# Performance work log

Hardware: AMD Instinct MI355X
Metric: run time of the kernel (lower is better)

The kernel has to match this reference:

```python
"""One inference step (2 trunk layers) of a hybrid decoder: interleaved GLA (layer 0) / HGRN2 (layer 1) token mixers,
each layer wrapped in a macaron pair of half-step SwiGLU FFNs, followed by a gated per-layer input embedding.
Pre-RMSNorm before every sub-layer, plain residual adds, one final RMSNorm.

Inputs:
  x_prompt   (BATCH, SEQ, D_MODEL)          new sequences, positions 0..SEQ-1, zero initial state
  x_sample   (DEC_BATCH, DEC_SEQ, D_MODEL)  new tokens at positions PAST_LEN..PAST_LEN+DEC_SEQ-1
  state_gla  (N_GLA, DEC_BATCH, GLA_HEADS, GLA_DK, GLA_DV)      GLA recurrent matrix state per GLA layer
  state_hgrn (N_HGRN, DEC_BATCH, HGRN_HEADS, HGRN_DF, HGRN_DI)  HGRN2 expanded state per HGRN2 layer
  p_prompt   (DEPTH, BATCH, SEQ, PLE_DIM), p_sample (DEPTH, DEC_BATCH, DEC_SEQ, PLE_DIM)  per-layer input embeddings
  then all weights.
Returns the tuple
  (y_prompt        (BATCH, SEQ, D_MODEL),
   y_sample        (DEC_BATCH, DEC_SEQ, D_MODEL),
   new_gla_prompt  (N_GLA, BATCH, GLA_HEADS, GLA_DK, GLA_DV),
   new_gla_sample  (N_GLA, DEC_BATCH, GLA_HEADS, GLA_DK, GLA_DV),
   new_hgrn_prompt (N_HGRN, BATCH, HGRN_HEADS, HGRN_DF, HGRN_DI),
   new_hgrn_sample (N_HGRN, DEC_BATCH, HGRN_HEADS, HGRN_DF, HGRN_DI))
"""
import jax, jax.numpy as jnp
from jax import lax
import numpy as np

D_MODEL = 1024
BATCH = 8
SEQ = 2048
DEPTH = 2
DEC_BATCH = 128
DEC_SEQ = 4

N_MIXERS = 2
N_GLA = (DEPTH + 1) // 2
N_HGRN = DEPTH // 2
CHUNK = 64
GLA_HEADS = 4
GLA_KEY_DIM = D_MODEL // 2
GLA_VAL_DIM = D_MODEL
GLA_DK = GLA_KEY_DIM // GLA_HEADS
GLA_DV = GLA_VAL_DIM // GLA_HEADS
GLA_GATE_RANK = 16
GLA_GATE_NORM = 16.0
HGRN_EXPAND = 128
HGRN_HEADS = D_MODEL // HGRN_EXPAND
HGRN_F_DIM = D_MODEL
HGRN_I_DIM = D_MODEL
HGRN_DF = HGRN_F_DIM // HGRN_HEADS
HGRN_DI = HGRN_I_DIM // HGRN_HEADS
D_FF = 2816
PLE_DIM = 256
RMS_EPS = 1e-6


def rms_norm(x, w):
    xf = x.astype(jnp.float32)
    y = xf * lax.rsqrt(jnp.mean(xf * xf, axis=-1, keepdims=True) + RMS_EPS)
    return (y * w.astype(jnp.float32)).astype(x.dtype)


def swiglu(h, w_gu, w_down):
    gate, up = jnp.split(h @ w_gu, 2, axis=-1)
    return (jax.nn.silu(gate) * up) @ w_down


def chunked_gated_linear_recurrence(q, k, v, g, s0, scale):
    '''S_t = diag(exp(g_t)) S_{t-1} + k_t^T v_t ; o_t = scale * q_t S_t  (per-token, inclusive of t).
    q, k, g: (B, T, H, K); v: (B, T, H, V); s0: (B, H, K, V). Chunks of length c are a blocking
    device only: intra-chunk terms use the exact masked pairwise decay, so every token reads
    exactly the state after its own update. Returns o (B, T, H, V) and final state (B, H, K, V).'''
    B, T, H, K = q.shape
    V = v.shape[-1]
    c = min(CHUNK, T)
    n = -(-T // c)
    pad = n * c - T
    f32 = jnp.float32
    q, k, v, g = (a.astype(f32) for a in (q, k, v, g))
    if pad:
        pw = ((0, 0), (0, pad), (0, 0), (0, 0))
        q, k, v, g = (jnp.pad(a, pw) for a in (q, k, v, g))
    to_chunks = lambda a: jnp.moveaxis(a.reshape(B, n, c, H, a.shape[-1]), 1, 0)
    mask = jnp.tril(jnp.ones((c, c), dtype=bool))[None, :, :, None, None]

    def step(S, inp):
        qc, kc, vc, gc = inp
        b = jnp.cumsum(gc, axis=1)
        rel = b[:, :, None] - b[:, None, :]
        decay = jnp.exp(jnp.where(mask, rel, -jnp.inf))
        attn = jnp.einsum('bthk,bshk,btshk->bhts', qc, kc, decay) * scale
        o_intra = jnp.einsum('bhts,bshv->bthv', attn, vc)
        o_inter = jnp.einsum('bthk,bhkv->bthv', qc * jnp.exp(b), S) * scale
        b_last = b[:, -1]
        k_dec = kc * jnp.exp(b_last[:, None] - b)
        S_new = S * jnp.exp(b_last)[..., None] + jnp.einsum('bshk,bshv->bhkv', k_dec, vc)
        return S_new, o_intra + o_inter

    S, o = lax.scan(step, s0.astype(f32), (to_chunks(q), to_chunks(k), to_chunks(v), to_chunks(g)))
    o = jnp.moveaxis(o, 0, 1).reshape(B, n * c, H, V)[:, :T]
    return o, S.astype(s0.dtype)


def gla_mixer(u, w_in, w_gk_up, b_gk, gn, w_out, s0):
    B, T, _ = u.shape
    z = u @ w_in
    cuts = np.cumsum([GLA_KEY_DIM, GLA_KEY_DIM, GLA_VAL_DIM, GLA_VAL_DIM]).tolist()
    q, k, v, g, r = jnp.split(z, cuts, axis=-1)
    gk = jax.nn.log_sigmoid((r @ w_gk_up + b_gk).astype(jnp.float32)) / GLA_GATE_NORM
    heads = lambda a, d: a.reshape(B, T, GLA_HEADS, d)
    o, s = chunked_gated_linear_recurrence(heads(q, GLA_DK), heads(k, GLA_DK), heads(v, GLA_DV),
                                           heads(gk, GLA_DK), s0, GLA_DK ** -0.5)
    o = rms_norm(o.astype(u.dtype), gn) * jax.nn.silu(heads(g, GLA_DV))
    return o.reshape(B, T, GLA_VAL_DIM) @ w_out, s


def hgrn2_mixer(u, w_in, gn, w_out, lb, s0):
    B, T, _ = u.shape
    z = u @ w_in
    cuts = [HGRN_F_DIM, 2 * HGRN_F_DIM, 2 * HGRN_F_DIM + HGRN_I_DIM]
    q, f, i, g = jnp.split(z, cuts, axis=-1)
    q = jax.nn.silu(q)
    f = f.astype(jnp.float32)
    log_f = jnp.logaddexp(jnp.log(lb), jnp.log1p(-lb) + jax.nn.log_sigmoid(f))
    k = (1.0 - lb) * jax.nn.sigmoid(-f)
    heads = lambda a, d: a.reshape(B, T, HGRN_HEADS, d)
    o, s = chunked_gated_linear_recurrence(heads(q, HGRN_DF), heads(k, HGRN_DF), heads(i, HGRN_DI),
                                           heads(log_f, HGRN_DF), s0, 1.0)
    o = rms_norm(o.astype(u.dtype), gn) * jax.nn.silu(heads(g, HGRN_DI))
    return o.reshape(B, T, HGRN_I_DIM) @ w_out, s


def trunk(x, p, st_gla, st_hgrn, ffn1_norm, ffn1_w_gu, ffn1_w_down, mix_norm,
          gla_w_in, gla_w_gk_up, gla_b_gk, gla_gn, gla_w_out,
          hgrn_w_in, hgrn_gn, hgrn_w_out, hgrn_lower_bounds,
          ffn2_norm, ffn2_w_gu, ffn2_w_down, ple_norm, ple_w_gate, ple_w_proj, final_norm):
    lbs = jax.nn.softmax(hgrn_lower_bounds.astype(jnp.float32), axis=0)
    lbs = jnp.cumsum(lbs, axis=0) - lbs[0]
    new_gla, new_hgrn = [], []
    h = x
    for li in range(DEPTH):
        h = h + 0.5 * swiglu(rms_norm(h, ffn1_norm[li]), ffn1_w_gu[li], ffn1_w_down[li])
        u = rms_norm(h, mix_norm[li])
        j = li // N_MIXERS
        if li % N_MIXERS == 0:
            m, s = gla_mixer(u, gla_w_in[j], gla_w_gk_up[j], gla_b_gk[j], gla_gn[j], gla_w_out[j], st_gla[j])
            new_gla.append(s)
        else:
            m, s = hgrn2_mixer(u, hgrn_w_in[j], hgrn_gn[j], hgrn_w_out[j], lbs[li], st_hgrn[j])
            new_hgrn.append(s)
        h = h + m
        h = h + 0.5 * swiglu(rms_norm(h, ffn2_norm[li]), ffn2_w_gu[li], ffn2_w_down[li])
        gate = jax.nn.sigmoid(rms_norm(h, ple_norm[li]) @ ple_w_gate[li])
        h = h + gate * (p[li] @ ple_w_proj[li])
    return rms_norm(h, final_norm), jnp.stack(new_gla), jnp.stack(new_hgrn)


def setup_inputs(seed: int = 0) -> dict:
    key = jax.random.key(seed)
    ks = iter(jax.random.split(key, 40))
    nrm = lambda shape, scale: jax.random.normal(next(ks), shape, jnp.float32) * scale
    gain = lambda shape: 1.0 + nrm(shape, 0.02)
    D = D_MODEL
    gla_in_w = 2 * GLA_KEY_DIM + 2 * GLA_VAL_DIM + GLA_GATE_RANK
    hgrn_in_w = 2 * HGRN_F_DIM + 2 * HGRN_I_DIM
    return {
        'x_prompt': nrm((BATCH, SEQ, D), 1.0),
        'x_sample': nrm((DEC_BATCH, DEC_SEQ, D), 1.0),
        'state_gla': nrm((N_GLA, DEC_BATCH, GLA_HEADS, GLA_DK, GLA_DV), 0.5),
        'state_hgrn': nrm((N_HGRN, DEC_BATCH, HGRN_HEADS, HGRN_DF, HGRN_DI), 0.5),
        'p_prompt': nrm((DEPTH, BATCH, SEQ, PLE_DIM), 1.0),
        'p_sample': nrm((DEPTH, DEC_BATCH, DEC_SEQ, PLE_DIM), 1.0),
        'ffn1_norm': gain((DEPTH, D)),
        'ffn1_w_gu': nrm((DEPTH, D, 2 * D_FF), D ** -0.5),
        'ffn1_w_down': nrm((DEPTH, D_FF, D), D_FF ** -0.5),
        'mix_norm': gain((DEPTH, D)),
        'gla_w_in': nrm((N_GLA, D, gla_in_w), D ** -0.5),
        'gla_w_gk_up': nrm((N_GLA, GLA_GATE_RANK, GLA_KEY_DIM), GLA_GATE_RANK ** -0.5),
        'gla_b_gk': nrm((N_GLA, GLA_KEY_DIM), 0.1),
        'gla_gn': gain((N_GLA, GLA_DV)),
        'gla_w_out': nrm((N_GLA, GLA_VAL_DIM, D), GLA_VAL_DIM ** -0.5),
        'hgrn_w_in': nrm((N_HGRN, D, hgrn_in_w), D ** -0.5),
        'hgrn_gn': gain((N_HGRN, HGRN_DI)),
        'hgrn_w_out': nrm((N_HGRN, HGRN_I_DIM, D), HGRN_I_DIM ** -0.5),
        'hgrn_lower_bounds': nrm((DEPTH, HGRN_F_DIM), 0.1),
        'ffn2_norm': gain((DEPTH, D)),
        'ffn2_w_gu': nrm((DEPTH, D, 2 * D_FF), D ** -0.5),
        'ffn2_w_down': nrm((DEPTH, D_FF, D), D_FF ** -0.5),
        'ple_norm': gain((DEPTH, D)),
        'ple_w_gate': nrm((DEPTH, D, D), D ** -0.5),
        'ple_w_proj': nrm((DEPTH, PLE_DIM, D), PLE_DIM ** -0.5),
        'final_norm': gain((D,)),
    }


def reference(x_prompt, x_sample, state_gla, state_hgrn, p_prompt, p_sample,
              ffn1_norm, ffn1_w_gu, ffn1_w_down, mix_norm,
              gla_w_in, gla_w_gk_up, gla_b_gk, gla_gn, gla_w_out,
              hgrn_w_in, hgrn_gn, hgrn_w_out, hgrn_lower_bounds,
              ffn2_norm, ffn2_w_gu, ffn2_w_down, ple_norm, ple_w_gate, ple_w_proj, final_norm):
    weights = (ffn1_norm, ffn1_w_gu, ffn1_w_down, mix_norm,
               gla_w_in, gla_w_gk_up, gla_b_gk, gla_gn, gla_w_out,
               hgrn_w_in, hgrn_gn, hgrn_w_out, hgrn_lower_bounds,
               ffn2_norm, ffn2_w_gu, ffn2_w_down, ple_norm, ple_w_gate, ple_w_proj, final_norm)
    bp = x_prompt.shape[0]
    zero_gla = jnp.zeros((N_GLA, bp, GLA_HEADS, GLA_DK, GLA_DV), jnp.float32)
    zero_hgrn = jnp.zeros((N_HGRN, bp, HGRN_HEADS, HGRN_DF, HGRN_DI), jnp.float32)
    y_prompt, gla_prompt, hgrn_prompt = trunk(x_prompt, p_prompt, zero_gla, zero_hgrn, *weights)
    y_sample, gla_sample, hgrn_sample = trunk(x_sample, p_sample, state_gla, state_hgrn, *weights)
    return (y_prompt, y_sample, gla_prompt, gla_sample, hgrn_prompt, hgrn_sample)
```

## Files before the change

kernel.hip:

```cpp
#include <hip/hip_runtime.h>
#include <cstdio>
#include <cstdint>
#ifndef MK_N_LAUNCHES
#define MK_N_LAUNCHES 1
#endif
#ifndef PROBE_MODE
#define PROBE_MODE 0
#endif
#ifndef EXTRA_SYNCS
#define EXTRA_SYNCS 0
#endif
namespace pg8 {
#define PG8_LAS __attribute__((address_space(3)))
typedef unsigned short bf16_t;
typedef short bf16x8 __attribute__((ext_vector_type(8)));
typedef float f32x4 __attribute__((ext_vector_type(4)));
typedef unsigned u32x4 __attribute__((ext_vector_type(4)));
constexpr int BM = 256, BK = 64, HALF = 128, HTB = HALF * BK * 2  , STAGE_BYTES = 8 * HTB, NXCD = 8, WGM = 8;

__host__ __device__ __forceinline__ int lds_byte(int r, int c) { const int st = (r >> 4) * 2 + (c >> 5), rr = r & 15, cc = c & 31, ob = rr * 64 + cc * 2; return st * 1024 + (ob ^ (((ob >> 9) & 1) << 5)); }
__host__ __device__ __forceinline__ void stage_rc(int b, int& R, int& C) { const int st = b / 1024, sb = b % 1024, swz = sb ^ (((sb >> 9) & 1) << 5); R = (st >> 1) * 16 + swz / 64; C = (st & 1) * 32 + (swz % 64) / 2; }
__host__ __device__ __forceinline__ int perm32(int rho) { const int n = rho >> 4, i = rho & 15; return 8 * (i >> 2) + 4 * n + (i & 3); }

struct Unit { int pm, pn; };
struct Gemm { const bf16_t* A; const bf16_t* Bt; int M, N, K; };

struct StaticOrder {
    int nM, nN, nwg, G, c;
    __host__ __device__ void init(int M, int N, int G_, int c_) { nM = M / BM; nN = N / BM; nwg = nM * nN; G = G_; c = c_; }
    __host__ __device__ bool next(int i, Unit& u) const {
        const long L = (long)i * G + c; if (L >= nwg) return false;
        int wgid = (int)L; { const int q = nwg / NXCD, r = nwg % NXCD, xcd = wgid % NXCD, off = wgid / NXCD; wgid = (xcd < r ? xcd * (q + 1) : r * (q + 1) + (xcd - r) * q) + off; }
        const int nig = WGM * nN, gid = wgid / nig, fm = gid * WGM, gsz = (nM - fm) < WGM ? (nM - fm) : WGM;
        u.pm = fm + ((wgid % nig) % gsz); u.pn = (wgid % nig) / gsz; return true;
    }
    __device__ __forceinline__ void a_ready(const Unit&) const {}
    __device__ __forceinline__ void done(const Unit&) const {}
};

__device__ __forceinline__ unsigned cvt_pk_bf16(float lo, float hi) { unsigned r; asm volatile("v_cvt_pk_bf16_f32 %0, %1, %2" : "=v"(r) : "v"(lo), "v"(hi)); return r; }
typedef float f32x2 __attribute__((ext_vector_type(2)));
typedef unsigned u32x2 __attribute__((ext_vector_type(2)));
__device__ __forceinline__ float row_scale(const float* rs, int row) {
    const f32x4* p = (const f32x4*)(rs + (size_t)row * 16);
    const f32x4 a = p[0], b = p[1], c = p[2], d = p[3];
    const float s = ((a[0] + a[1]) + (a[2] + a[3])) + ((b[0] + b[1]) + (b[2] + b[3])) + ((c[0] + c[1]) + (c[2] + c[3])) + ((d[0] + d[1]) + (d[2] + d[3]));
    return rsqrtf(s * (1.0f / 1024.0f) + 1e-6f);
}
__device__ __forceinline__ float sigm(float x) { return __builtin_amdgcn_rcpf(1.0f + __expf(-x)); }
struct EpiSwiglu {
    static constexpr bool PERM = true, AFTER_DRAIN = false;
    bf16_t* O; int ldc; const float* rs;
    __device__ __forceinline__ void operator()(const f32x4 (&acc)[2][2][4][2], const Unit& u, int wr, int wc, int fr_, int fq_) const {
        int ln_ = fr_ + 16 * fq_; asm volatile("" : "+v"(ln_)); const int fr = ln_ & 15, fq = ln_ >> 4;
        const int row0 = u.pm * BM + wr * 64 + fr, col0 = u.pn * HALF + wc * 32 + 8 * fq;
#pragma unroll
        for (int ai = 0; ai < 2; ++ai)
#pragma unroll
            for (int m = 0; m < 4; ++m) { const int row = row0 + ai * HALF + m * 16; const float s = row_scale(rs, row);
                float o[8];
#pragma unroll
                for (int n = 0; n < 2; ++n)
#pragma unroll
                    for (int i = 0; i < 4; ++i) { const float g = acc[ai][0][m][n][i] * s, up = acc[ai][1][m][n][i] * s; o[n * 4 + i] = g * sigm(g) * up; }
                u32x4 w; w.x = cvt_pk_bf16(o[0], o[1]); w.y = cvt_pk_bf16(o[2], o[3]); w.z = cvt_pk_bf16(o[4], o[5]); w.w = cvt_pk_bf16(o[6], o[7]);
                *(u32x4*)(O + (size_t)row * ldc + col0) = w; }
    }
};
struct EpiZ {
    static constexpr bool PERM = true, AFTER_DRAIN = false;
    bf16_t* Z; int ldz; const float* rs; float* R; int r_tile;
    __device__ __forceinline__ void operator()(const f32x4 (&acc)[2][2][4][2], const Unit& u, int wr, int wc, int fr_, int fq_) const {
        int ln_ = fr_ + 16 * fq_; asm volatile("" : "+v"(ln_)); const int fr = ln_ & 15, fq = ln_ >> 4;
        const int row0 = u.pm * BM + wr * 64 + fr, col0 = u.pn * BM + wc * 32 + 8 * fq;
        if (u.pn == r_tile) {
            if (wc == 0 && fq < 2) {
#pragma unroll
                for (int ai = 0; ai < 2; ++ai)
#pragma unroll
                    for (int m = 0; m < 4; ++m) { const int row = row0 + ai * HALF + m * 16; const float s = row_scale(rs, row);
#pragma unroll
                        for (int n = 0; n < 2; ++n) *(f32x4*)(R + (size_t)row * 16 + 8 * fq + 4 * n) = acc[ai][0][m][n] * s; }
            }
            return;
        }
#pragma unroll
        for (int ai = 0; ai < 2; ++ai)
#pragma unroll
            for (int m = 0; m < 4; ++m) { const int row = row0 + ai * HALF + m * 16; const float s = row_scale(rs, row);
#pragma unroll
                for (int bj = 0; bj < 2; ++bj) { const f32x4 v0 = acc[ai][bj][m][0] * s, v1 = acc[ai][bj][m][1] * s;
                    u32x4 w; w.x = cvt_pk_bf16(v0[0], v0[1]); w.y = cvt_pk_bf16(v0[2], v0[3]); w.z = cvt_pk_bf16(v1[0], v1[1]); w.w = cvt_pk_bf16(v1[2], v1[3]);
                    *(u32x4*)(Z + (size_t)row * ldz + col0 + bj * HALF) = w; } }
    }
};
struct EpiResid {
    static constexpr bool PERM = false, AFTER_DRAIN = false;
    float* h; bf16_t* hb; float* rs_out; float alpha;
    __device__ __forceinline__ void operator()(const f32x4 (&acc)[2][2][4][2], const Unit& u, int wr, int wc, int fr_, int fq_) const {
        int ln_ = fr_ + 16 * fq_; asm volatile("" : "+v"(ln_)); const int fr = ln_ & 15, fq = ln_ >> 4;
        const int row0 = u.pm * BM + wr * 64 + fr, col0 = u.pn * BM + wc * 32 + 4 * fq;
#pragma unroll
        for (int ai = 0; ai < 2; ++ai)
#pragma unroll
            for (int m = 0; m < 4; ++m) { const int row = row0 + ai * HALF + m * 16; float ss = 0.f;
#pragma unroll
                for (int bj = 0; bj < 2; ++bj)
#pragma unroll
                    for (int n = 0; n < 2; ++n) { const size_t off = (size_t)row * 1024 + col0 + bj * HALF + n * 16;
                        const f32x4 o = *(const f32x4*)(h + off) + acc[ai][bj][m][n] * alpha; *(f32x4*)(h + off) = o;
                        ss += (o[0] * o[0] + o[1] * o[1]) + (o[2] * o[2] + o[3] * o[3]);
                        u32x2 w; w.x = cvt_pk_bf16(o[0], o[1]); w.y = cvt_pk_bf16(o[2], o[3]); *(u32x2*)(hb + off) = w; }
                ss += __shfl_xor(ss, 16); ss += __shfl_xor(ss, 32);
                if (fq == 0) rs_out[(size_t)row * 16 + u.pn * 4 + wc] = ss; }
    }
};
struct EpiStoreF32 {
    static constexpr bool PERM = false, AFTER_DRAIN = false;
    float* O;
    __device__ __forceinline__ void operator()(const f32x4 (&acc)[2][2][4][2], const Unit& u, int wr, int wc, int fr_, int fq_) const {
        int ln_ = fr_ + 16 * fq_; asm volatile("" : "+v"(ln_)); const int fr = ln_ & 15, fq = ln_ >> 4;
        const int row0 = u.pm * BM + wr * 64 + fr, col0 = u.pn * BM + wc * 32 + 4 * fq;
#pragma unroll
        for (int ai = 0; ai < 2; ++ai)
#pragma unroll
            for (int m = 0; m < 4; ++m)
#pragma unroll
                for (int bj = 0; bj < 2; ++bj)
#pragma unroll
                    for (int n = 0; n < 2; ++n) *(f32x4*)(O + (size_t)(row0 + ai * HALF + m * 16) * 1024 + col0 + bj * HALF + n * 16) = acc[ai][bj][m][n];
    }
};
struct EpiPle {
    static constexpr bool PERM = false, AFTER_DRAIN = false;
    float* h; bf16_t* hb; const float* rs_in; float* rs_out; const float* pp;
    __device__ __forceinline__ void operator()(const f32x4 (&acc)[2][2][4][2], const Unit& u, int wr, int wc, int fr_, int fq_) const {
        int ln_ = fr_ + 16 * fq_; asm volatile("" : "+v"(ln_)); const int fr = ln_ & 15, fq = ln_ >> 4;
        const int row0 = u.pm * BM + wr * 64 + fr, col0 = u.pn * BM + wc * 32 + 4 * fq;
#pragma unroll
        for (int ai = 0; ai < 2; ++ai)
#pragma unroll
            for (int m = 0; m < 4; ++m) { const int row = row0 + ai * HALF + m * 16; const float s = row_scale(rs_in, row); float ss = 0.f;
#pragma unroll
                for (int bj = 0; bj < 2; ++bj)
#pragma unroll
                    for (int n = 0; n < 2; ++n) { const size_t off = (size_t)row * 1024 + col0 + bj * HALF + n * 16;
                        const f32x4 a = acc[ai][bj][m][n] * s, p = *(const f32x4*)(pp + off); f32x4 o = *(const f32x4*)(h + off);
                        o[0] += sigm(a[0]) * p[0]; o[1] += sigm(a[1]) * p[1]; o[2] += sigm(a[2]) * p[2]; o[3] += sigm(a[3]) * p[3];
                        *(f32x4*)(h + off) = o; ss += (o[0] * o[0] + o[1] * o[1]) + (o[2] * o[2] + o[3] * o[3]);
                        u32x2 w; w.x = cvt_pk_bf16(o[0], o[1]); w.y = cvt_pk_bf16(o[2], o[3]); *(u32x2*)(hb + off) = w; }
                ss += __shfl_xor(ss, 16); ss += __shfl_xor(ss, 32);
                if (fq == 0) rs_out[(size_t)row * 16 + u.pn * 4 + wc] = ss; }
    }
};
template <class Epi, class Sched, bool ALIGN_EPI = false, bool SP2 = false>
__device__ __forceinline__ void gemm_phase(PG8_LAS unsigned char* lds, const Gemm g, const Sched& S, const Epi& E, const int tid) {
    const int wid = __builtin_amdgcn_readfirstlane(tid >> 6), lane = tid & 63, wr = wid >> 2, wc = wid & 3, fr = lane & 15, fq = lane >> 4;
    const int K = g.K, nt = K / BK;
    unsigned voffA[2], voffB[2];
#pragma unroll
    for (int i = 0; i < 2; ++i) { int R, C; stage_rc(tid * 16 + i * 8192, R, C); const int Rb = Epi::PERM ? ((R & ~31) + perm32(R & 31)) : R;
        voffA[i] = (unsigned)(R * K + C) * 2u; voffB[i] = (unsigned)(Rb * K + C) * 2u; }
    const size_t kstep = (size_t)(BK * 2);
    const size_t hstep = (size_t)HALF * K * 2;
    const size_t tstep = 2 * hstep;
    const unsigned ldsw = (unsigned)wid * 1024u;
    const int aoff = lds_byte(wr * 64 + fr, fq * 8), boff = lds_byte(wc * 32 + fr, fq * 8);
#define PG8_SA(b, h) (((b) * 2 + (h)) * HTB)
#define PG8_SB(b, h) ((4 + (b) * 2 + (h)) * HTB)
#define PG8_STAGE(bufoff, gbase, voff) do { _Pragma("unroll") for (int _i = 0; _i < 2; ++_i) \
        __builtin_amdgcn_global_load_lds((const unsigned*)((const char*)(gbase) + (voff)[_i]), (PG8_LAS unsigned*)(lds + (bufoff) + ldsw + _i * 8192), 16, 0, 0); } while (0)
#define PG8_LDA(dst, b, h) do { _Pragma("unroll") for (int m = 0; m < 4; ++m) _Pragma("unroll") for (int k = 0; k < 2; ++k) dst[m][k] = *(const PG8_LAS bf16x8*)(lds + PG8_SA(b, h) + aoff + m * 2048 + k * 1024); } while (0)
#define PG8_LDB(dst, b, h) do { _Pragma("unroll") for (int n = 0; n < 2; ++n) _Pragma("unroll") for (int k = 0; k < 2; ++k) dst[n][k] = *(const PG8_LAS bf16x8*)(lds + PG8_SB(b, h) + boff + n * 2048 + k * 1024); } while (0)
#define PG8_MMA(ai, bj, At, Bt) do { __builtin_amdgcn_s_setprio(1); _Pragma("unroll") for (int m = 0; m < 4; ++m) _Pragma("unroll") for (int n = 0; n < 2; ++n) _Pragma("unroll") for (int k = 0; k < 2; ++k) \
        acc[ai][bj][m][n] = __builtin_amdgcn_mfma_f32_16x16x32_bf16(Bt[n][k], At[m][k], acc[ai][bj][m][n], 0, 0, 0); __builtin_amdgcn_s_setprio(0); } while (0)
#define PG8_WAIT_V(n) asm volatile("s_waitcnt vmcnt(" #n ")" ::: "memory")
#define PG8_WAIT_L(n) asm volatile("s_waitcnt lgkmcnt(" #n ")" ::: "memory")
#define PG8_BAR __builtin_amdgcn_s_barrier()
#define PG8_SCHED __builtin_amdgcn_sched_barrier(0)
    Unit cur, nxt; int ui = 0;
    if (!S.next(0, cur)) return;
    f32x4 acc[2][2][4][2];
#pragma unroll
    for (int a = 0; a < 2; ++a)
#pragma unroll
        for (int b = 0; b < 2; ++b)
#pragma unroll
            for (int m = 0; m < 4; ++m)
#pragma unroll
                for (int n = 0; n < 2; ++n) acc[a][b][m][n] = (f32x4){0.f, 0.f, 0.f, 0.f};
    bf16x8 At[4][2], B0[2][2], B1[2][2];
    const char* cA = (const char*)g.A + (size_t)cur.pm * tstep; const char* cB = (const char*)g.Bt + (size_t)cur.pn * tstep;
    S.a_ready(cur);
    if constexpr (SP2) {
        PG8_STAGE(PG8_SB(0, 0), cB, voffB); PG8_STAGE(PG8_SB(0, 1), cB + hstep, voffB); PG8_STAGE(PG8_SA(0, 0), cA, voffA); PG8_STAGE(PG8_SA(0, 1), cA + hstep, voffA);
        if (wr == 1) PG8_BAR;
        PG8_WAIT_V(2); PG8_BAR;
        PG8_STAGE(PG8_SB(1, 0), cB + kstep, voffB); PG8_STAGE(PG8_SA(1, 0), cA + kstep, voffA); PG8_STAGE(PG8_SB(1, 1), cB + hstep + kstep, voffB);
        PG8_WAIT_V(6); PG8_BAR;
    } else {
        PG8_STAGE(PG8_SB(0, 0), cB, voffB); PG8_STAGE(PG8_SA(0, 0), cA, voffA); PG8_STAGE(PG8_SB(0, 1), cB + hstep, voffB); PG8_STAGE(PG8_SA(0, 1), cA + hstep, voffA);
        if (wr == 1) PG8_BAR;
        PG8_WAIT_V(4); PG8_BAR;
        PG8_STAGE(PG8_SB(1, 0), cB + kstep, voffB); PG8_STAGE(PG8_SA(1, 0), cA + kstep, voffA); PG8_STAGE(PG8_SB(1, 1), cB + hstep + kstep, voffB);
        PG8_WAIT_V(6); PG8_BAR;
    }
    for (;;) {
        const bool has_next = S.next(ui + 1, nxt);
        const char* nA = has_next ? (const char*)g.A + (size_t)nxt.pm * tstep : cA; const char* nB = has_next ? (const char*)g.Bt + (size_t)nxt.pn * tstep : cB;
        for (int t = 0; t < nt; t += 2) {
            const bool last = (t == nt - 2);
            const char* a1 = cA + (size_t)(t + 1) * kstep;
            const char* a2 = last ? nA : cA + (size_t)(t + 2) * kstep; const char* b2 = last ? nB : cB + (size_t)(t + 2) * kstep;
            const char* a3 = a2 + kstep; const char* b3 = b2 + kstep;
            if (last && has_next) S.a_ready(nxt);
            if constexpr (SP2) {
            PG8_LDB(B0, 0, 0); PG8_LDB(B1, 0, 1); PG8_SCHED; PG8_LDA(At, 0, 0); PG8_STAGE(PG8_SA(1, 1), a1 + hstep, voffA);
            PG8_WAIT_V(8); PG8_WAIT_L(0); PG8_BAR; PG8_MMA(0, 0, At, B0); PG8_MMA(0, 1, At, B1); PG8_BAR; PG8_SCHED;
            PG8_LDA(At, 0, 1); PG8_STAGE(PG8_SB(0, 0), b2, voffB); PG8_STAGE(PG8_SB(0, 1), b2 + hstep, voffB); PG8_STAGE(PG8_SA(0, 0), a2, voffA);
            PG8_WAIT_V(8); PG8_WAIT_L(0); PG8_BAR; PG8_MMA(1, 0, At, B0); PG8_MMA(1, 1, At, B1); PG8_BAR; PG8_SCHED;
            PG8_LDB(B0, 1, 0); PG8_LDB(B1, 1, 1); PG8_SCHED; PG8_LDA(At, 1, 0); PG8_STAGE(PG8_SA(0, 1), a2 + hstep, voffA);
            PG8_WAIT_V(8); PG8_WAIT_L(0); PG8_BAR; PG8_MMA(0, 0, At, B0); PG8_MMA(0, 1, At, B1); PG8_BAR; PG8_SCHED;
            PG8_LDA(At, 1, 1); PG8_STAGE(PG8_SB(1, 0), b3, voffB); PG8_STAGE(PG8_SB(1, 1), b3 + hstep, voffB); PG8_STAGE(PG8_SA(1, 0), a3, voffA);
            PG8_WAIT_V(8); PG8_WAIT_L(0); PG8_BAR; PG8_MMA(1, 0, At, B0); PG8_MMA(1, 1, At, B1); PG8_BAR; PG8_SCHED;
            } else {
            PG8_LDB(B0, 0, 0); PG8_SCHED; PG8_LDA(At, 0, 0); PG8_STAGE(PG8_SA(1, 1), a1 + hstep, voffA);
            PG8_WAIT_L(8); PG8_BAR; PG8_WAIT_L(0); PG8_MMA(0, 0, At, B0); PG8_BAR; PG8_SCHED;
            PG8_LDB(B1, 0, 1); PG8_STAGE(PG8_SB(0, 0), b2, voffB);
            PG8_BAR; PG8_WAIT_L(0); PG8_MMA(0, 1, At, B1); PG8_BAR;
            PG8_LDA(At, 0, 1); PG8_STAGE(PG8_SA(0, 0), a2, voffA);
            PG8_BAR; PG8_WAIT_L(0); PG8_MMA(1, 0, At, B0); PG8_BAR; PG8_SCHED;
            PG8_STAGE(PG8_SB(0, 1), b2 + hstep, voffB);
            PG8_WAIT_V(6); PG8_BAR; PG8_MMA(1, 1, At, B1); PG8_BAR;
            PG8_LDB(B0, 1, 0); PG8_SCHED; PG8_LDA(At, 1, 0); PG8_STAGE(PG8_SA(0, 1), a2 + hstep, voffA);
            PG8_WAIT_L(8); PG8_BAR; PG8_WAIT_L(0); PG8_MMA(0, 0, At, B0); PG8_BAR; PG8_SCHED;
            PG8_LDB(B1, 1, 1); PG8_STAGE(PG8_SB(1, 0), b3, voffB);
            PG8_BAR; PG8_WAIT_L(0); PG8_MMA(0, 1, At, B1); PG8_BAR;
            PG8_LDA(At, 1, 1); PG8_STAGE(PG8_SA(1, 0), a3, voffA);
            PG8_BAR; PG8_WAIT_L(0); PG8_MMA(1, 0, At, B0); PG8_BAR; PG8_SCHED;
            PG8_STAGE(PG8_SB(1, 1), b3 + hstep, voffB);
            PG8_WAIT_V(6); PG8_BAR; PG8_MMA(1, 1, At, B1); PG8_BAR;
            }
        }
        if constexpr (ALIGN_EPI) { if (wr == 0) PG8_BAR; }
        if constexpr (!Epi::AFTER_DRAIN) { E(acc, cur, wr, wc, fr, fq); S.done(cur); }
        if (!has_next) break;
#pragma unroll
        for (int a = 0; a < 2; ++a)
#pragma unroll
            for (int b = 0; b < 2; ++b)
#pragma unroll
                for (int m = 0; m < 4; ++m)
#pragma unroll
                    for (int n = 0; n < 2; ++n) acc[a][b][m][n] = (f32x4){0.f, 0.f, 0.f, 0.f};
        cur = nxt; cA = nA; cB = nB; ++ui;
        if constexpr (ALIGN_EPI) { if (wr == 1) PG8_BAR; }
    }
    PG8_WAIT_V(0);
    if constexpr (!ALIGN_EPI) { if (wr == 0) PG8_BAR; }
    PG8_BAR;
    if constexpr (Epi::AFTER_DRAIN) { E.fused(acc, cur, wr, wc, fr, fq, lds, wid, lane); S.done(cur); }
#undef PG8_SA
#undef PG8_SB
#undef PG8_STAGE
#undef PG8_LDA
#undef PG8_LDB
#undef PG8_MMA
#undef PG8_WAIT_V
#undef PG8_WAIT_L
#undef PG8_BAR
#undef PG8_SCHED
}
}
#include <hip/hip_cooperative_groups.h>
namespace cg = cooperative_groups;
#define LAS __attribute__((address_space(3)))
typedef unsigned short bf16;
typedef float f32x4 __attribute__((ext_vector_type(4)));
typedef short bf16x8 __attribute__((ext_vector_type(8)));
typedef unsigned v4u __attribute__((ext_vector_type(4)));
typedef unsigned v2u __attribute__((ext_vector_type(2)));
constexpr int D = 1024, NPR = 16384, NSM = 512, M = NPR + NSM, SEQ = 2048, NB = 8, DB = 128, FF = 2816, PLE = 256, NCH = 32;
constexpr int NWAVES = 8, LDS_BYTES = 147456, NPH = 22;
constexpr size_t WGU_SZ = (size_t)5632 * 1024 * 2, WDN_SZ = (size_t)1024 * 2816 * 2, WSQ_SZ = (size_t)1024 * 1024 * 2, WPP_SZ = (size_t)1024 * 256 * 2;
constexpr size_t OFF_WGU = 0, OFF_WDN = OFF_WGU + 4 * WGU_SZ, OFF_WGIN = OFF_WDN + 4 * WDN_SZ, OFF_WHIN = OFF_WGIN + (size_t)3328 * 1024 * 2,
    OFF_WOUT = OFF_WHIN + (size_t)4096 * 1024 * 2, OFF_WPG = OFF_WOUT + 2 * WSQ_SZ, OFF_WPP = OFF_WPG + 2 * WSQ_SZ, OFF_HB = OFF_WPP + 2 * WPP_SZ;
constexpr size_t HB_SZ = (size_t)M * 1024 * 2;
constexpr size_t OFF_BIG = OFF_HB + 2 * HB_SZ, OFF_PB = OFF_BIG + (size_t)M * 4096 * 2, PB_SZ = (size_t)M * 256 * 2, OFF_AB = OFF_PB + 2 * PB_SZ,
    OFF_DB = OFF_AB + (size_t)2048 * 4096 * 2, OFF_RS = OFF_DB + (size_t)2048 * 128 * 4, RS_SZ = (size_t)M * 16 * 4, OFF_R = OFF_RS + 2 * RS_SZ, WS_END = OFF_R + RS_SZ, OFF_CTL = WS_END, CTL_BYTES = 16384, WS_TOTAL = OFF_CTL + CTL_BYTES;
constexpr size_t OUT_YS = (size_t)NPR * D, OUT_GP = (size_t)M * D, OUT_GS = OUT_GP + 1048576, OUT_HP = OUT_GS + 16777216, OUT_HS = OUT_HP + 1048576, OUT_END = OUT_HS + 16777216;

__device__ __forceinline__ float bf2f(unsigned short u) { return __uint_as_float((unsigned)u << 16); }
__device__ __forceinline__ float bflo(unsigned u) { return __uint_as_float(u << 16); }
__device__ __forceinline__ float bfhi(unsigned u) { return __uint_as_float(u & 0xffff0000u); }
__device__ __forceinline__ unsigned pk2(float lo, float hi) { return pg8::cvt_pk_bf16(lo, hi); }
__device__ __forceinline__ float sigm(float x) { return __builtin_amdgcn_rcpf(1.0f + __expf(-x)); }
__device__ __forceinline__ float logsig(float x) { return fminf(x, 0.f) - __logf(1.0f + __expf(-fabsf(x))); }
__device__ __forceinline__ float wave_sum(float v) {
#pragma unroll
    for (int o = 1; o < 64; o <<= 1) v += __shfl_xor(v, o);
    return v;
}
#define LDS_WAIT() asm volatile("s_waitcnt lgkmcnt(0)" ::: "memory")

__device__ __forceinline__ void tr_item(const float* W, int Nsrc, int K, bf16* WT, const float* sk, int item, int nblk, int mode, int nvalid, LAS float* scr, int lane) {
    const int kb = item / nblk, nb = item % nblk, k0 = 64 * kb, n0 = 32 * nb;
    int src0 = n0, valid = 32;
    if (mode == 1) { const int pn = n0 >> 8, within = n0 & 255, half = within >> 7, j = within & 127; src0 = half * FF + 128 * pn + j; }
    if (mode == 2) { valid = nvalid - n0; valid = valid < 0 ? 0 : (valid > 32 ? 32 : valid); }
    const int c = lane & 31;
#pragma unroll
    for (int i = 0; i < 32; ++i) { const int kk = 2 * i + (lane >> 5); float v = 0.f; if (c < valid) v = W[(size_t)(k0 + kk) * Nsrc + src0 + c]; if (sk) v *= sk[k0 + kk]; scr[kk * 33 + c] = v; }
    LDS_WAIT();
    const int ch = lane & 7;
#pragma unroll
    for (int j = 0; j < 4; ++j) { const int n = (lane >> 3) + 8 * j; const LAS float* s = scr + (8 * ch) * 33 + n;
        v4u o; o.x = pk2(s[0 * 33], s[1 * 33]); o.y = pk2(s[2 * 33], s[3 * 33]); o.z = pk2(s[4 * 33], s[5 * 33]); o.w = pk2(s[6 * 33], s[7 * 33]);
        *(v4u*)(WT + (size_t)(n0 + n) * K + k0 + 8 * ch) = o; }
    LDS_WAIT();
}
struct Args { const float* in[26]; float* out; unsigned char* ws; int ph_lo, ph_hi; };
typedef const Args __attribute__((address_space(4))) CArgs;

__device__ __forceinline__ void prologue(CArgs* a, unsigned char* ws, float* outp, LAS unsigned char* lds, int tid, int bid, int G) {
    const int lane = tid & 63, wave = tid >> 6;
    LAS float* scr = (LAS float*)(lds + wave * 16384);
    const int gw = bid * NWAVES + wave, NGW = G * NWAVES;
    constexpr int I_GU = 16 * 176, I_DN = 44 * 32, I_GIN = 16 * 104, I_HIN = 16 * 128, I_SQ = 16 * 32, I_PP = 4 * 32;
    constexpr int NITEMS = 4 * I_GU + 4 * I_DN + I_GIN + I_HIN + 4 * I_SQ + 2 * I_PP;
    for (int it = gw; it < NITEMS; it += NGW) {
        int r = it;
        if (r < 4 * I_GU) { const int q = r / I_GU, li = q >> 1, f = q & 1; r -= q * I_GU;
            tr_item((f ? a->in[20] : a->in[7]) + (size_t)li * 1024 * 5632, 5632, 1024, (bf16*)(ws + OFF_WGU + q * WGU_SZ), (f ? a->in[19] : a->in[6]) + li * 1024, r, 176, 1, 0, scr, lane); continue; }
        r -= 4 * I_GU;
        if (r < 4 * I_DN) { const int q = r / I_DN, li = q >> 1, f = q & 1; r -= q * I_DN;
            tr_item((f ? a->in[21] : a->in[8]) + (size_t)li * 2816 * 1024, 1024, 2816, (bf16*)(ws + OFF_WDN + q * WDN_SZ), nullptr, r, 32, 0, 0, scr, lane); continue; }
        r -= 4 * I_DN;
        if (r < I_GIN) { tr_item(a->in[10], 3088, 1024, (bf16*)(ws + OFF_WGIN), a->in[9], r, 104, 2, 3088, scr, lane); continue; }
        r -= I_GIN;
        if (r < I_HIN) { tr_item(a->in[15], 4096, 1024, (bf16*)(ws + OFF_WHIN), a->in[9] + 1024, r, 128, 0, 0, scr, lane); continue; }
        r -= I_HIN;
        if (r < I_SQ) { tr_item(a->in[14], 1024, 1024, (bf16*)(ws + OFF_WOUT), nullptr, r, 32, 0, 0, scr, lane); continue; }
        r -= I_SQ;
        if (r < I_SQ) { tr_item(a->in[17], 1024, 1024, (bf16*)(ws + OFF_WOUT + WSQ_SZ), nullptr, r, 32, 0, 0, scr, lane); continue; }
        r -= I_SQ;
        if (r < 2 * I_SQ) { const int li = r / I_SQ; r -= li * I_SQ;
            tr_item(a->in[23] + (size_t)li * 1024 * 1024, 1024, 1024, (bf16*)(ws + OFF_WPG + li * WSQ_SZ), a->in[22] + li * 1024, r, 32, 0, 0, scr, lane); continue; }
        r -= 2 * I_SQ;
        { const int li = r / I_PP; r -= li * I_PP;
            tr_item(a->in[24] + (size_t)li * 256 * 1024, 1024, 256, (bf16*)(ws + OFF_WPP + li * WPP_SZ), nullptr, r, 32, 0, 0, scr, lane); }
    }
    bf16* hb = (bf16*)(ws + OFF_HB); float* rs = (float*)(ws + OFF_RS);
    for (int m = gw; m < M; m += NGW) {
        const float* xr = m < NPR ? a->in[0] + (size_t)m * D : a->in[1] + (size_t)(m - NPR) * D;
        float ss = 0.f;
#pragma unroll
        for (int j = 0; j < 4; ++j) { const f32x4 v = *((const f32x4*)xr + lane + 64 * j); ss += (v[0] * v[0] + v[1] * v[1]) + (v[2] * v[2] + v[3] * v[3]);
            *((f32x4*)(outp + (size_t)m * D) + lane + 64 * j) = v; v2u w; w.x = pk2(v[0], v[1]); w.y = pk2(v[2], v[3]); *((v2u*)(hb + (size_t)m * D) + lane + 64 * j) = w; }
        ss = wave_sum(ss);
        if (lane < 16) rs[(size_t)m * 16 + lane] = lane == 0 ? ss : 0.f;
    }
    const int gt = bid * (NWAVES * 64) + tid, NGT = G * NWAVES * 64;
    for (int e = gt; e < 2 * M * 32; e += NGT) { const int li = e / (M * 32), rem = e % (M * 32), m = rem >> 5, c8 = (rem & 31) * 8;
        const float* src = m < NPR ? a->in[4] + ((size_t)li * NPR + m) * 256 + c8 : a->in[5] + ((size_t)li * NSM + (m - NPR)) * 256 + c8;
        const f32x4 v0 = *(const f32x4*)src, v1 = *(const f32x4*)(src + 4);
        v4u w; w.x = pk2(v0[0], v0[1]); w.y = pk2(v0[2], v0[3]); w.z = pk2(v1[0], v1[1]); w.w = pk2(v1[2], v1[3]);
        *(v4u*)((bf16*)(ws + OFF_PB + li * PB_SZ) + (size_t)m * 256 + c8) = w; }
}
template <bool HG> struct MX {
    static constexpr int H = HG ? 8 : 4, DV = HG ? 128 : 256, LDZ = HG ? 4096 : 3328, KC = HG ? 1024 : 512, VC = HG ? 2048 : 1024, GC = HG ? 3072 : 2048, VR = DV / 64, NVG = DV / 16, NVR = DV / 64;
    static constexpr float scale = HG ? 1.0f : 0.08838834764831845f;
};
template <bool HG> __device__ __forceinline__ void prep_phase(LAS unsigned char* lds, bf16* Z, const float* R, const float* wup, const float* bgk, const float* lowb, bf16* AB, float* DBUF, int tid, int bid, int G) {
    typedef MX<HG> C; constexpr int H = C::H, DV = C::DV, LDZ = C::LDZ, KC = C::KC, VC = C::VC, VR = C::VR, VP = DV + 8, QP = 136;
    LAS float* gl = (LAS float*)lds; LAS float* segs = (LAS float*)(lds + 32768);
    LAS bf16* qe_s = (LAS bf16*)(lds + 34816); LAS bf16* kn_s = (LAS bf16*)(lds + 52224); LAS bf16* kd_s = (LAS bf16*)(lds + 69632); LAS bf16* v_s = (LAS bf16*)(lds + 87040);
    const int t = tid >> 3, cs = tid & 7, j0 = cs * 16, lane = tid & 63, w = tid >> 6;
    for (int unit = bid; unit < NB * H * NCH; unit += G) {
        const int n = unit % NCH, bh = unit / NCH, h = bh % H, b = bh / H;
        const size_t tok0 = (size_t)b * SEQ + 64 * n, m = tok0 + t;
        __syncthreads();
        float lbc[16];
        {
            float g[16];
            if constexpr (!HG) {
                f32x4 r4[4];
#pragma unroll
                for (int i = 0; i < 4; ++i) r4[i] = *(const f32x4*)(R + m * 16 + 4 * i);
#pragma unroll
                for (int q = 0; q < 4; ++q) { const f32x4 bv = *(const f32x4*)(bgk + h * 128 + j0 + 4 * q); g[4 * q] = bv[0]; g[4 * q + 1] = bv[1]; g[4 * q + 2] = bv[2]; g[4 * q + 3] = bv[3]; }
#pragma unroll
                for (int i = 0; i < 16; ++i) { const float ri = r4[i >> 2][i & 3]; const float* wp = wup + i * 512 + h * 128 + j0;
#pragma unroll
                    for (int q = 0; q < 4; ++q) { const f32x4 wv = *(const f32x4*)(wp + 4 * q); g[4 * q] += ri * wv[0]; g[4 * q + 1] += ri * wv[1]; g[4 * q + 2] += ri * wv[2]; g[4 * q + 3] += ri * wv[3]; } }
#pragma unroll
                for (int jj = 0; jj < 16; ++jj) { g[jj] = logsig(g[jj]) * (1.0f / 16.0f); lbc[jj] = 0.f; }
            } else {
                const v4u f0 = *(const v4u*)(Z + m * LDZ + KC + h * 128 + j0), f1 = *(const v4u*)(Z + m * LDZ + KC + h * 128 + j0 + 8);
                const unsigned fw[8] = {f0.x, f0.y, f0.z, f0.w, f1.x, f1.y, f1.z, f1.w};
#pragma unroll
                for (int jj = 0; jj < 16; ++jj) { const float f = (jj & 1) ? bfhi(fw[jj >> 1]) : bflo(fw[jj >> 1]);
                    const float x0 = lowb[h * 128 + j0 + jj], x1 = lowb[1024 + h * 128 + j0 + jj];
                    const float a = logsig(x1 - x0), b2 = logsig(x0 - x1) + logsig(f), mx = fmaxf(a, b2);
                    g[jj] = mx + __logf(1.0f + __expf(-fabsf(a - b2))); lbc[jj] = sigm(x0 - x1); }
            }
#pragma unroll
            for (int q = 0; q < 4; ++q) *(LAS f32x4*)(gl + t * 128 + j0 + 4 * q) = (f32x4){g[4 * q], g[4 * q + 1], g[4 * q + 2], g[4 * q + 3]};
        }
        __syncthreads();
        {
            const int j = tid & 127, sg = tid >> 7; float acc = 0.f;
#pragma unroll
            for (int i = 0; i < 16; ++i) { acc += gl[(16 * sg + i) * 128 + j]; gl[(16 * sg + i) * 128 + j] = acc; }
            segs[sg * 128 + j] = acc;
            __syncthreads();
            float off = 0.f;
            for (int s2 = 0; s2 < sg; ++s2) off += segs[s2 * 128 + j];
            if (sg) {
#pragma unroll
                for (int i = 0; i < 16; ++i) gl[(16 * sg + i) * 128 + j] += off; }
        }
        __syncthreads();
        {
            bf16* qp = Z + m * LDZ + h * 128 + j0; const bf16* kp = Z + m * LDZ + KC + h * 128 + j0;
            const v4u q0 = *(const v4u*)qp, q1 = *(const v4u*)(qp + 8), k0 = *(const v4u*)kp, k1 = *(const v4u*)(kp + 8);
            const unsigned qw[8] = {q0.x, q0.y, q0.z, q0.w, q1.x, q1.y, q1.z, q1.w}, kw[8] = {k0.x, k0.y, k0.z, k0.w, k1.x, k1.y, k1.z, k1.w};
            float bb[16], bl[16];
#pragma unroll
            for (int q = 0; q < 4; ++q) { const f32x4 x = *(const LAS f32x4*)(gl + t * 128 + j0 + 4 * q), y = *(const LAS f32x4*)(gl + 63 * 128 + j0 + 4 * q);
                bb[4 * q] = x[0]; bb[4 * q + 1] = x[1]; bb[4 * q + 2] = x[2]; bb[4 * q + 3] = x[3]; bl[4 * q] = y[0]; bl[4 * q + 1] = y[1]; bl[4 * q + 2] = y[2]; bl[4 * q + 3] = y[3]; }
            float qe[16], kn[16], kd[16];
#pragma unroll
            for (int jj = 0; jj < 16; ++jj) { float qv = (jj & 1) ? bfhi(qw[jj >> 1]) : bflo(qw[jj >> 1]); float kv = (jj & 1) ? bfhi(kw[jj >> 1]) : bflo(kw[jj >> 1]);
                if constexpr (HG) { qv = qv * sigm(qv); kv = lbc[jj] * sigm(-kv); }
                qe[jj] = qv * __expf(bb[jj]) * C::scale; kn[jj] = kv * __expf(-bb[jj]); kd[jj] = kv * __expf(bl[jj] - bb[jj]); }
            v4u o0, o1;
            o0.x = pk2(qe[0], qe[1]); o0.y = pk2(qe[2], qe[3]); o0.z = pk2(qe[4], qe[5]); o0.w = pk2(qe[6], qe[7]); o1.x = pk2(qe[8], qe[9]); o1.y = pk2(qe[10], qe[11]); o1.z = pk2(qe[12], qe[13]); o1.w = pk2(qe[14], qe[15]);
            *(v4u*)qp = o0; *(v4u*)(qp + 8) = o1; *(LAS v4u*)(qe_s + t * QP + j0) = o0; *(LAS v4u*)(qe_s + t * QP + j0 + 8) = o1;
            o0.x = pk2(kn[0], kn[1]); o0.y = pk2(kn[2], kn[3]); o0.z = pk2(kn[4], kn[5]); o0.w = pk2(kn[6], kn[7]); o1.x = pk2(kn[8], kn[9]); o1.y = pk2(kn[10], kn[11]); o1.z = pk2(kn[12], kn[13]); o1.w = pk2(kn[14], kn[15]);
            *(LAS v4u*)(kn_s + t * QP + j0) = o0; *(LAS v4u*)(kn_s + t * QP + j0 + 8) = o1;
            o0.x = pk2(kd[0], kd[1]); o0.y = pk2(kd[2], kd[3]); o0.z = pk2(kd[4], kd[5]); o0.w = pk2(kd[6], kd[7]); o1.x = pk2(kd[8], kd[9]); o1.y = pk2(kd[10], kd[11]); o1.z = pk2(kd[12], kd[13]); o1.w = pk2(kd[14], kd[15]);
            *(LAS v4u*)(kd_s + t * QP + j0) = o0; *(LAS v4u*)(kd_s + t * QP + j0 + 8) = o1;
            if (t == 63) {
#pragma unroll
                for (int q = 0; q < 4; ++q) *(f32x4*)(DBUF + (size_t)unit * 128 + j0 + 4 * q) = (f32x4){__expf(bl[4 * q]), __expf(bl[4 * q + 1]), __expf(bl[4 * q + 2]), __expf(bl[4 * q + 3])}; }
            const bf16* vp = Z + m * LDZ + VC + h * DV + cs * (DV / 8);
#pragma unroll
            for (int q = 0; q < DV / 64; ++q) *(LAS v4u*)(v_s + t * VP + cs * (DV / 8) + 8 * q) = *(const v4u*)(vp + 8 * q);
        }
        __syncthreads();
        {
            const int r = lane & 15, quad = lane >> 4, tb = w >> 1;
#pragma unroll
            for (int e = 0; e < 2; ++e) { const int sb = 2 * (w & 1) + e; f32x4 c = {0.f, 0.f, 0.f, 0.f};
                if (sb <= tb) {
#pragma unroll
                    for (int ks = 0; ks < 4; ++ks) { const bf16x8 av = *(const LAS bf16x8*)(kn_s + (16 * sb + r) * QP + 32 * ks + 8 * quad), bv = *(const LAS bf16x8*)(qe_s + (16 * tb + r) * QP + 32 * ks + 8 * quad);
                        c = __builtin_amdgcn_mfma_f32_16x16x32_bf16(av, bv, c, 0, 0, 0); } }
                const int tc = 16 * tb + r, s0 = 16 * sb + 4 * quad;
                v2u o; o.x = pk2(s0 <= tc ? c[0] : 0.f, s0 + 1 <= tc ? c[1] : 0.f); o.y = pk2(s0 + 2 <= tc ? c[2] : 0.f, s0 + 3 <= tc ? c[3] : 0.f);
                *(v2u*)(AB + (size_t)unit * 4096 + tc * 64 + s0) = o; }
        }
        {
            const int j = tid >> 2, sq = tid & 3; unsigned pw[8];
#pragma unroll
            for (int i = 0; i < 8; ++i) pw[i] = (unsigned)kd_s[(16 * sq + 2 * i) * QP + j] | ((unsigned)kd_s[(16 * sq + 2 * i + 1) * QP + j] << 16);
            bf16* dst = Z + (tok0 + (j >> 1)) * LDZ + KC + h * 128 + (j & 1) * 64 + 16 * sq;
            *(v4u*)dst = (v4u){pw[0], pw[1], pw[2], pw[3]}; *(v4u*)(dst + 8) = (v4u){pw[4], pw[5], pw[6], pw[7]};
        }
        for (int c = tid; c < DV * 4; c += NWAVES * 64) { const int v = c >> 2, sq = c & 3; unsigned pw[8];
#pragma unroll
            for (int i = 0; i < 8; ++i) pw[i] = (unsigned)v_s[(16 * sq + 2 * i) * VP + v] | ((unsigned)v_s[(16 * sq + 2 * i + 1) * VP + v] << 16);
            bf16* dst = Z + (tok0 + v / VR) * LDZ + VC + h * DV + (v % VR) * 64 + 16 * sq;
            *(v4u*)dst = (v4u){pw[0], pw[1], pw[2], pw[3]}; *(v4u*)(dst + 8) = (v4u){pw[4], pw[5], pw[6], pw[7]}; }
    }
}
template <bool HG> __device__ __forceinline__ void scan_stream(const bf16* Z, const bf16* AB, const float* DBUF, bf16* O, float* Sout, int sid, int lane) {
    typedef MX<HG> C; constexpr int H = C::H, DV = C::DV, LDZ = C::LDZ, KC = C::KC, VC = C::VC, VR = C::VR, NVG = C::NVG;
    const int vg = sid % NVG, bh = sid / NVG, h = bh % H, b = bh / H, r = lane & 15, quad = lane >> 4;
    f32x4 S[8];
#pragma unroll
    for (int i = 0; i < 8; ++i) S[i] = (f32x4){0.f, 0.f, 0.f, 0.f};
    const int v = 16 * vg + r;
    for (int n = 0; n < NCH; ++n) {
        const int unit = bh * NCH + n; const size_t tok0 = (size_t)b * SEQ + 64 * n;
        const bf16* vtp = Z + (tok0 + v / VR) * LDZ + VC + h * DV + (v % VR) * 64 + 8 * quad;
        const bf16x8 vb0 = *(const bf16x8*)vtp, vb1 = *(const bf16x8*)(vtp + 32);
        v2u qlo[4][4], qhi[4][4]; bf16x8 af[4][2], kf[8][2]; f32x4 dv[8];
#pragma unroll
        for (int tb = 0; tb < 4; ++tb) { const bf16* qp = Z + (tok0 + 16 * tb + r) * LDZ + h * 128 + 4 * quad;
#pragma unroll
            for (int ks = 0; ks < 4; ++ks) { qlo[tb][ks] = *(const v2u*)(qp + 32 * ks); qhi[tb][ks] = *(const v2u*)(qp + 32 * ks + 16); }
            const bf16* ap = AB + (size_t)unit * 4096 + (16 * tb + r) * 64 + 8 * quad;
            af[tb][0] = *(const bf16x8*)ap; af[tb][1] = *(const bf16x8*)(ap + 32); }
        __builtin_amdgcn_sched_barrier(0);
        bf16x8 sb[4];
#pragma unroll
        for (int ks = 0; ks < 4; ++ks) { v4u p; p.x = pk2(S[2 * ks][0], S[2 * ks][1]); p.y = pk2(S[2 * ks][2], S[2 * ks][3]); p.z = pk2(S[2 * ks + 1][0], S[2 * ks + 1][1]); p.w = pk2(S[2 * ks + 1][2], S[2 * ks + 1][3]);
            sb[ks] = __builtin_bit_cast(bf16x8, p); }
        f32x4 o[4];
#pragma unroll
        for (int tb = 0; tb < 4; ++tb) { o[tb] = (f32x4){0.f, 0.f, 0.f, 0.f};
#pragma unroll
            for (int ks = 0; ks < 4; ++ks)
                o[tb] = __builtin_amdgcn_mfma_f32_16x16x32_bf16(__builtin_bit_cast(bf16x8, ((v4u){qlo[tb][ks].x, qlo[tb][ks].y, qhi[tb][ks].x, qhi[tb][ks].y})), sb[ks], o[tb], 0, 0, 0);
            o[tb] = __builtin_amdgcn_mfma_f32_16x16x32_bf16(af[tb][0], vb0, o[tb], 0, 0, 0);
            o[tb] = __builtin_amdgcn_mfma_f32_16x16x32_bf16(af[tb][1], vb1, o[tb], 0, 0, 0); }
        __builtin_amdgcn_sched_barrier(0);
#pragma unroll
        for (int kb = 0; kb < 8; ++kb) { const int k = 16 * kb + r; const bf16* kp = Z + (tok0 + (k >> 1)) * LDZ + KC + h * 128 + (k & 1) * 64 + 8 * quad;
            kf[kb][0] = *(const bf16x8*)kp; kf[kb][1] = *(const bf16x8*)(kp + 32); }
#pragma unroll
        for (int kb = 0; kb < 8; ++kb) dv[kb] = *(const f32x4*)(DBUF + (size_t)unit * 128 + 16 * kb + 4 * quad);
        __builtin_amdgcn_sched_barrier(0);
#pragma unroll
        for (int tb = 0; tb < 4; ++tb) { bf16* op = O + (tok0 + 16 * tb + 4 * quad) * 1024 + h * DV + 16 * vg + r;
            const unsigned p01 = pk2(o[tb][0], o[tb][1]), p23 = pk2(o[tb][2], o[tb][3]);
            op[0] = (bf16)(p01 & 0xffffu); op[1024] = (bf16)(p01 >> 16); op[2048] = (bf16)(p23 & 0xffffu); op[3072] = (bf16)(p23 >> 16); }
#pragma unroll
        for (int kb = 0; kb < 8; ++kb) { S[kb] = S[kb] * dv[kb];
            S[kb] = __builtin_amdgcn_mfma_f32_16x16x32_bf16(kf[kb][0], vb0, S[kb], 0, 0, 0);
            S[kb] = __builtin_amdgcn_mfma_f32_16x16x32_bf16(kf[kb][1], vb1, S[kb], 0, 0, 0); }
    }
#pragma unroll
    for (int kb = 0; kb < 8; ++kb)
#pragma unroll
        for (int j = 0; j < 4; ++j) Sout[((size_t)bh * 128 + 16 * kb + 4 * quad + j) * DV + v] = S[kb][j];
}
template <bool HG> __device__ __forceinline__ void sample_unit(LAS float* wl, const bf16* Z, const float* R, const float* wup, const float* bgk, const float* lowb, const float* S0, float* Sout, bf16* O, int u, int lane) {
    typedef MX<HG> C; constexpr int H = C::H, DV = C::DV, LDZ = C::LDZ, KC = C::KC, VC = C::VC, NVR = C::NVR;
    const int vr = u % NVR, bh = u / NVR, h = bh % H, b = bh / H; const size_t m0 = (size_t)NPR + 4 * b;
    float pa[10];
#pragma unroll
    for (int i = 0; i < 10; ++i) pa[i] = 0.f;
#pragma unroll
    for (int kk = 0; kk < 2; ++kk) { const int k = lane + 64 * kk, hk = h * 128 + k; float g[4], q[4], kv[4];
#pragma unroll
        for (int t = 0; t < 4; ++t) { const bf16* zr = Z + (m0 + t) * LDZ; q[t] = bf2f(zr[hk]); const float kz = bf2f(zr[KC + hk]);
            if constexpr (!HG) { float x = bgk[hk];
#pragma unroll
                for (int i = 0; i < 16; ++i) x += R[(m0 + t) * 16 + i] * wup[i * 512 + hk];
                g[t] = logsig(x) * (1.0f / 16.0f); kv[t] = kz;
            } else { const float x0 = lowb[hk], x1 = lowb[1024 + hk]; const float a = logsig(x1 - x0), b2 = logsig(x0 - x1) + logsig(kz), mx = fmaxf(a, b2);
                g[t] = mx + __logf(1.0f + __expf(-fabsf(a - b2))); kv[t] = sigm(x0 - x1) * sigm(-kz); q[t] = q[t] * sigm(q[t]); } }
        float bb[4]; bb[0] = g[0]; bb[1] = bb[0] + g[1]; bb[2] = bb[1] + g[2]; bb[3] = bb[2] + g[3];
        float qe[4], kn[4];
#pragma unroll
        for (int t = 0; t < 4; ++t) { qe[t] = q[t] * __expf(bb[t]) * C::scale; kn[t] = kv[t] * __expf(-bb[t]); wl[k * 12 + t] = qe[t]; wl[k * 12 + 4 + t] = kv[t] * __expf(bb[3] - bb[t]); }
        wl[k * 12 + 8] = __expf(bb[3]);
        int idx = 0;
#pragma unroll
        for (int t = 0; t < 4; ++t)
#pragma unroll
            for (int s = 0; s <= t; ++s) pa[idx++] += qe[t] * kn[s];
    }
#pragma unroll
    for (int i = 0; i < 10; ++i) pa[i] = wave_sum(pa[i]);
    float vv[4], o[4];
#pragma unroll
    for (int s = 0; s < 4; ++s) vv[s] = bf2f(Z[(m0 + s) * LDZ + VC + h * DV + 64 * vr + lane]);
    { int idx = 0;
#pragma unroll
        for (int t = 0; t < 4; ++t) { o[t] = 0.f;
#pragma unroll
            for (int s = 0; s <= t; ++s) o[t] += pa[idx++] * vv[s]; } }
    LDS_WAIT();
    const float* sp = S0 + ((size_t)bh * 128) * DV + 64 * vr + lane; float* dp = Sout + ((size_t)bh * 128) * DV + 64 * vr + lane;
#pragma unroll 8
    for (int k = 0; k < 128; ++k) { const float s0 = sp[(size_t)k * DV]; const f32x4 q4 = *(const LAS f32x4*)(wl + k * 12), k4 = *(const LAS f32x4*)(wl + k * 12 + 4); const float d = wl[k * 12 + 8];
        o[0] += q4[0] * s0; o[1] += q4[1] * s0; o[2] += q4[2] * s0; o[3] += q4[3] * s0;
        dp[(size_t)k * DV] = d * s0 + ((k4[0] * vv[0] + k4[1] * vv[1]) + (k4[2] * vv[2] + k4[3] * vv[3])); }
#pragma unroll
    for (int t = 0; t < 4; ++t) O[(m0 + t) * 1024 + h * DV + 64 * vr + lane] = (bf16)(pk2(o[t], 0.f) & 0xffffu);
    LDS_WAIT();
}
template <bool HG> __device__ __forceinline__ void gate_phase(const bf16* Z, bf16* O, const float* gn, int gw, int ngw, int lane) {
    typedef MX<HG> C; constexpr int H = C::H, DV = C::DV, LDZ = C::LDZ, GC = C::GC, E = DV / 64;
    for (int task = gw; task < M * H; task += ngw) { const int m = task / H, h = task % H;
        bf16* op = O + (size_t)m * 1024 + h * DV + E * lane; const bf16* gp = Z + (size_t)m * LDZ + GC + h * DV + E * lane;
        float x[E], g[E];
        if constexpr (E == 4) { const v2u xo = *(const v2u*)op, go = *(const v2u*)gp; x[0] = bflo(xo.x); x[1] = bfhi(xo.x); x[2] = bflo(xo.y); x[3] = bfhi(xo.y); g[0] = bflo(go.x); g[1] = bfhi(go.x); g[2] = bflo(go.y); g[3] = bfhi(go.y); }
        else { const unsigned xo = *(const unsigned*)op, go = *(const unsigned*)gp; x[0] = bflo(xo); x[1] = bfhi(xo); g[0] = bflo(go); g[1] = bfhi(go); }
        float ss = 0.f;
#pragma unroll
        for (int e = 0; e < E; ++e) ss += x[e] * x[e];
        ss = wave_sum(ss); const float rinv = rsqrtf(ss * (1.0f / DV) + 1e-6f);
        float y[E];
#pragma unroll
        for (int e = 0; e < E; ++e) y[e] = x[e] * rinv * gn[E * lane + e] * (g[e] * sigm(g[e]));
        if constexpr (E == 4) { v2u w; w.x = pk2(y[0], y[1]); w.y = pk2(y[2], y[3]); *(v2u*)op = w; } else { *(unsigned*)op = pk2(y[0], y[1]); }
    }
}
template <int NKS> __device__ __forceinline__ void mini_acc(f32x4 (&acc)[2][4], const bf16* ap, size_t lda, const bf16* bp, size_t ldb) {
#pragma unroll
    for (int c = 0; c < NKS; c += 4) {
        bf16x8 af[4][2], bfr[4][4];
#pragma unroll
        for (int ks = 0; ks < 4; ++ks) if (c + ks < NKS) {
#pragma unroll
            for (int rb = 0; rb < 2; ++rb) af[ks][rb] = *(const bf16x8*)(ap + (size_t)(16 * rb) * lda + 32 * (c + ks));
#pragma unroll
            for (int cb = 0; cb < 4; ++cb) bfr[ks][cb] = *(const bf16x8*)(bp + (size_t)(16 * cb) * ldb + 32 * (c + ks)); }
        __builtin_amdgcn_sched_barrier(0);
#pragma unroll
        for (int ks = 0; ks < 4; ++ks) if (c + ks < NKS) {
#pragma unroll
            for (int rb = 0; rb < 2; ++rb)
#pragma unroll
                for (int cb = 0; cb < 4; ++cb) acc[rb][cb] = __builtin_amdgcn_mfma_f32_16x16x32_bf16(bfr[ks][cb], af[ks][rb], acc[rb][cb], 0, 0, 0); }
        __builtin_amdgcn_sched_barrier(0);
    }
}
template <int MODE, int K> __device__ __forceinline__ void mini_gemm(LAS unsigned char* lds, const bf16* A, const bf16* Bt, const bf16* A2, const bf16* Bt2, float* h, bf16* hb_out, const float* rs_in, float* rs_out, float alpha, int tid, int bid, int G) {
    const int lane = tid & 63, w = tid >> 6, r = lane & 15, quad = lane >> 4;
    LAS float* P = (LAS float*)lds; LAS float* P2 = (LAS float*)(lds + 65536);
    for (int mt = bid; mt < 256; mt += G) {
        const int rt = mt >> 4, ct = mt & 15, row0 = NPR + 32 * rt, col0 = 64 * ct;
        f32x4 acc[2][4];
#pragma unroll
        for (int rb = 0; rb < 2; ++rb)
#pragma unroll
            for (int cb = 0; cb < 4; ++cb) acc[rb][cb] = (f32x4){0.f, 0.f, 0.f, 0.f};
        constexpr int KW = K / 8;
        mini_acc<KW / 32>(acc, A + (size_t)(row0 + r) * K + w * KW + 8 * quad, K, Bt + (size_t)(col0 + r) * K + w * KW + 8 * quad, K);
#pragma unroll
        for (int rb = 0; rb < 2; ++rb)
#pragma unroll
            for (int cb = 0; cb < 4; ++cb) *(LAS f32x4*)(P + (w * 32 + 16 * rb + r) * 64 + 16 * cb + 4 * quad) = acc[rb][cb];
        if constexpr (MODE == 1) {
#pragma unroll
            for (int rb = 0; rb < 2; ++rb)
#pragma unroll
                for (int cb = 0; cb < 4; ++cb) acc[rb][cb] = (f32x4){0.f, 0.f, 0.f, 0.f};
            mini_acc<1>(acc, A2 + (size_t)(row0 + r) * 256 + w * 32 + 8 * quad, 256, Bt2 + (size_t)(col0 + r) * 256 + w * 32 + 8 * quad, 256);
#pragma unroll
            for (int rb = 0; rb < 2; ++rb)
#pragma unroll
                for (int cb = 0; cb < 4; ++cb) *(LAS f32x4*)(P2 + (w * 32 + 16 * rb + r) * 64 + 16 * cb + 4 * quad) = acc[rb][cb];
        }
        __syncthreads();
        const int row = tid >> 4, c4 = (tid & 15) * 4; f32x4 v = {0.f, 0.f, 0.f, 0.f}, v2 = {0.f, 0.f, 0.f, 0.f};
#pragma unroll
        for (int ww = 0; ww < 8; ++ww) { v += *(const LAS f32x4*)(P + (ww * 32 + row) * 64 + c4); if constexpr (MODE == 1) v2 += *(const LAS f32x4*)(P2 + (ww * 32 + row) * 64 + c4); }
        const int grow = row0 + row; const size_t off = (size_t)grow * 1024 + col0 + c4;
        f32x4 o = *(const f32x4*)(h + off);
        if constexpr (MODE == 0) o += v * alpha;
        else { const float s = pg8::row_scale(rs_in, grow); o[0] += sigm(v[0] * s) * v2[0]; o[1] += sigm(v[1] * s) * v2[1]; o[2] += sigm(v[2] * s) * v2[2]; o[3] += sigm(v[3] * s) * v2[3]; }
        *(f32x4*)(h + off) = o; v2u pw; pw.x = pk2(o[0], o[1]); pw.y = pk2(o[2], o[3]); *(v2u*)(hb_out + off) = pw;
        float ss = (o[0] * o[0] + o[1] * o[1]) + (o[2] * o[2] + o[3] * o[3]);
        ss += __shfl_xor(ss, 1); ss += __shfl_xor(ss, 2); ss += __shfl_xor(ss, 4); ss += __shfl_xor(ss, 8);
        if ((tid & 15) == 0) rs_out[(size_t)grow * 16 + ct] = ss;
        __syncthreads();
    }
}
#define XB_TMO      128
#define XB_XCNT(j)  (256  + 64 * (j))
#define XB_XSUB(j)  (1280 + 64 * (j))
#define XB_XGEN(j)  (2304 + 64 * (j))
#define XB_TOP      3328
#define XB_TOPGEN   3392
#define XCD_BAR_WORDS 3456
#define XB_SPIN_CAP (1u << 18)

__device__ __forceinline__ unsigned xb_ld(unsigned* p)              { return __hip_atomic_load(p, __ATOMIC_RELAXED, __HIP_MEMORY_SCOPE_AGENT); }
__device__ __forceinline__ unsigned xb_add(unsigned* p, unsigned v) { return __hip_atomic_fetch_add(p, v, __ATOMIC_RELAXED, __HIP_MEMORY_SCOPE_AGENT); }
__device__ __forceinline__ unsigned xb_xcc_id() { return (unsigned)__builtin_amdgcn_s_getreg((3 << 11) | 20) & 0xFu; }
#define XB_SPIN(cond, bar) do { unsigned _sp = 0; while (cond) { __builtin_amdgcn_s_sleep(1); \
    if ((++_sp & 255u) == 0u) { if (xb_ld(&(bar)[XB_TMO])) break; if (_sp > XB_SPIN_CAP) { atomicAdd(&(bar)[XB_TMO], 1u); break; } } } } while (0)

struct XcdBarrier {
    unsigned* bar; unsigned x;
    volatile LAS unsigned* st;
};

__device__ __forceinline__ XcdBarrier xcd_barrier_post(unsigned* bar, volatile LAS unsigned* st) {
    XcdBarrier b; b.bar = bar; b.x = xb_xcc_id(); b.st = st;
    if (threadIdx.x == 0) (void)xb_add(&bar[XB_XCNT(b.x)], 1u);
    return b;
}
__device__ __forceinline__ void xcd_barrier_complete(unsigned* bar, unsigned x, unsigned& nloc, unsigned& nx) {
    const unsigned G = gridDim.x * gridDim.y * gridDim.z;
    unsigned sum, cnt, mine, sp = 0u;
    for (;;) {
        sum = 0u; cnt = 0u; mine = 0u;
#pragma unroll
        for (unsigned j = 0; j < 16; ++j) { const unsigned c = xb_ld(&bar[XB_XCNT(j)]); sum += c; cnt += (c > 0u) ? 1u : 0u; mine = (j == x) ? c : mine; }
        if (sum == G) break;
        __builtin_amdgcn_s_sleep(1);
        if ((++sp & 255u) == 0u) { if (xb_ld(&bar[XB_TMO])) break; if (sp > XB_SPIN_CAP) { atomicAdd(&bar[XB_TMO], 1u); break; } }
    }
    nloc = mine > 0u ? mine : 1u; nx = cnt > 0u ? cnt : 1u;
}

__device__ __forceinline__ void xcd_barrier(const XcdBarrier& b) {
    asm volatile("s_waitcnt vmcnt(0)" ::: "memory");
    __syncthreads();
    if (threadIdx.x == 0) {
        unsigned* bar = b.bar;
        __builtin_amdgcn_s_waitcnt(0);
        unsigned nloc = b.st[0], nx = b.st[1];
        if (nloc == 0u) { xcd_barrier_complete(bar, b.x, nloc, nx); b.st[0] = nloc; b.st[1] = nx; }
        const unsigned old = xb_add(&bar[XB_XSUB(b.x)], 1u);
        const unsigned gen = old / nloc;
        if (old + 1u == (gen + 1u) * nloc) {
            __builtin_amdgcn_fence(__ATOMIC_RELEASE, "agent");
            asm volatile("s_waitcnt vmcnt(0)" ::: "memory");
            const unsigned og = xb_add(&bar[XB_TOP], 1u);
            const unsigned tg = og / nx;
            if (og + 1u == (tg + 1u) * nx) xb_add(&bar[XB_TOPGEN], 1u);
            else XB_SPIN(xb_ld(&bar[XB_TOPGEN]) == tg, bar);
            __builtin_amdgcn_fence(__ATOMIC_ACQUIRE, "agent");
            xb_add(&bar[XB_XGEN(b.x)], 1u);
            asm volatile("s_waitcnt vmcnt(0)" ::: "memory");
        } else {
            XB_SPIN(xb_ld(&bar[XB_XGEN(b.x)]) == gen, bar);
            __builtin_amdgcn_fence(__ATOMIC_ACQUIRE, "agent");
            asm volatile("s_waitcnt vmcnt(0)" ::: "memory");
        }
    }
    __syncthreads();
}

#define MK_TID() int wave = wave_s; asm volatile("" : "+s"(wave)); unsigned ones_ = ~0u; asm volatile("" : "+s"(ones_)); \
    const int lane = (int)__builtin_amdgcn_mbcnt_hi(ones_, __builtin_amdgcn_mbcnt_lo(ones_, 0u)); const int tid = wave * 64 + lane; const int gw = bid * NWAVES + wave, NGW = G * NWAVES; (void)gw; (void)NGW; (void)tid; (void)lane
__global__ void __launch_bounds__(NWAVES * 64, 2) fwd_kernel(Args a) {
    extern __shared__ __attribute__((aligned(16))) unsigned char lds_raw[];
    LAS unsigned char* lds = (LAS unsigned char*)lds_raw;
    cg::grid_group grid = cg::this_grid();
    const int wave_s = __builtin_amdgcn_readfirstlane((int)threadIdx.x >> 6);
    volatile LAS unsigned* bst = (volatile LAS unsigned*)(lds + 131072 + 256);
    if (threadIdx.x < 2) bst[threadIdx.x] = 0u;
    __syncthreads();
    const XcdBarrier xbar = xcd_barrier_post((unsigned*)(a.ws + OFF_CTL), bst);
    const int ph_lo = a.ph_lo, ph_hi = a.ph_hi;
    for (int ph_ = ph_lo; ph_ < ph_hi; ++ph_) {
#if PROBE_MODE
      const int kk_ = (ph_ - 1) % 10; const bool mid_ = ph_ > 0 && ph_ < NPH - 1;
      const int nrep = (PROBE_MODE == 1 && ph_ == 0) || (PROBE_MODE == 2 && mid_ && (kk_ == 0 || kk_ == 7)) || (PROBE_MODE == 3 && mid_ && kk_ == 2) || (PROBE_MODE == 4 && mid_ && kk_ == 4) ? 2 : 1;
      for (int rep = 0; rep < nrep; ++rep) {
#else
      {
#endif
        int ph = ph_; asm volatile("" : "+s"(ph));
        CArgs* ap = (CArgs*)__builtin_amdgcn_kernarg_segment_ptr(); asm volatile("" : "+s"(ap));
        int bid = blockIdx.x; asm volatile("" : "+s"(bid));
        int G = gridDim.x; asm volatile("" : "+s"(G));
        unsigned char* ws = ap->ws; float* hbuf = ap->out;
        if (ph == 0) { MK_TID(); prologue(ap, ws, hbuf, lds, tid, bid, G); }
        else if (ph == NPH - 1) {
            MK_TID(); const float* fw = ap->in[25];
            for (int m = gw; m < M; m += NGW) { f32x4* hr = (f32x4*)(hbuf + (size_t)m * D); f32x4 v[4]; float ss = 0.f;
#pragma unroll
                for (int j = 0; j < 4; ++j) { v[j] = hr[lane + 64 * j]; ss += (v[j][0] * v[j][0] + v[j][1] * v[j][1]) + (v[j][2] * v[j][2] + v[j][3] * v[j][3]); }
                ss = wave_sum(ss); const float rinv = rsqrtf(ss * (1.0f / D) + 1e-6f);
#pragma unroll
                for (int j = 0; j < 4; ++j) { const f32x4 wv = *((const f32x4*)fw + lane + 64 * j); hr[lane + 64 * j] = v[j] * rinv * wv; } }
        } else {
            const int li = (ph - 1) / 10, k = (ph - 1) % 10, cur = li;
            bf16* hb = (bf16*)(ws + OFF_HB + cur * HB_SZ); bf16* ob = (bf16*)(ws + OFF_HB + (cur ^ 1) * HB_SZ);
            float* rs0 = (float*)(ws + OFF_RS); float* rs1 = (float*)(ws + OFF_RS + RS_SZ); float* Rb = (float*)(ws + OFF_R);
            bf16* big = (bf16*)(ws + OFF_BIG);
            if (k == 0 || k == 7) { MK_TID();
                const int f = k == 7; pg8::Gemm g{hb, (const bf16*)(ws + OFF_WGU + (li * 2 + f) * WGU_SZ), M, 2 * FF, D};
                pg8::StaticOrder S; S.init(M, 2 * FF, G, bid); pg8::EpiSwiglu E{big, FF, rs0};
                pg8::gemm_phase<pg8::EpiSwiglu, pg8::StaticOrder, true, true>(lds, g, S, E, tid);
            } else if (k == 1 || k == 8 || k == 6) { MK_TID();
                pg8::Gemm g; float alpha; float* rso;
                if (k == 6) { g = pg8::Gemm{ob, (const bf16*)(ws + OFF_WOUT + li * WSQ_SZ), M, D, D}; alpha = 1.0f; rso = rs0; }
                else { const int f = k == 8; g = pg8::Gemm{big, (const bf16*)(ws + OFF_WDN + (li * 2 + f) * WDN_SZ), M, D, FF}; alpha = 0.5f; rso = rs1; }
                g.M = NPR; pg8::StaticOrder S; S.init(NPR, D, G, bid); pg8::EpiResid E{hbuf, hb, rso, alpha};
                pg8::gemm_phase<pg8::EpiResid, pg8::StaticOrder, true, true>(lds, g, S, E, tid);
                int tid2 = tid; asm volatile("" : "+v"(tid2));
                if (k == 6) mini_gemm<0, D>(lds, g.A, g.Bt, nullptr, nullptr, hbuf, hb, nullptr, rso, alpha, tid2, bid, G);
                else mini_gemm<0, FF>(lds, g.A, g.Bt, nullptr, nullptr, hbuf, hb, nullptr, rso, alpha, tid2, bid, G);
            } else if (k == 2) { MK_TID();
                const int N = li ? 4096 : 3328; pg8::Gemm g{hb, (const bf16*)(ws + (li ? OFF_WHIN : OFF_WGIN)), M, N, D};
                pg8::StaticOrder S; S.init(M, N, G, bid); pg8::EpiZ E{big, N, rs1, Rb, li ? -1 : 12};
                pg8::gemm_phase<pg8::EpiZ, pg8::StaticOrder, true, true>(lds, g, S, E, tid);
            } else if (k == 3) { MK_TID();
                if (li == 0) prep_phase<false>(lds, big, Rb, ap->in[11], ap->in[12], ap->in[18], (bf16*)(ws + OFF_AB), (float*)(ws + OFF_DB), tid, bid, G);
                else prep_phase<true>(lds, big, Rb, ap->in[11], ap->in[12], ap->in[18], (bf16*)(ws + OFF_AB), (float*)(ws + OFF_DB), tid, bid, G);
            } else if (k == 4) { MK_TID();
                if (wave < 2) {
                    for (int sid = bid * 2 + wave; sid < 512; sid += G * 2) {
                        if (li == 0) scan_stream<false>(big, (const bf16*)(ws + OFF_AB), (const float*)(ws + OFF_DB), ob, hbuf + OUT_GP, sid, lane);
                        else scan_stream<true>(big, (const bf16*)(ws + OFF_AB), (const float*)(ws + OFF_DB), ob, hbuf + OUT_HP, sid, lane);
                    }
                } else {
                    LAS float* wl = (LAS float*)(lds + wave * 8192);
                    for (int u = bid * 6 + (wave - 2); u < 2048; u += G * 6) {
                        if (li == 0) sample_unit<false>(wl, big, Rb, ap->in[11], ap->in[12], ap->in[18], ap->in[2], hbuf + OUT_GS, ob, u, lane);
                        else sample_unit<true>(wl, big, Rb, ap->in[11], ap->in[12], ap->in[18], ap->in[3], hbuf + OUT_HS, ob, u, lane);
                    }
                }
            } else if (k == 5) { MK_TID();
                if (li == 0) gate_phase<false>(big, ob, ap->in[13], gw, NGW, lane); else gate_phase<true>(big, ob, ap->in[16], gw, NGW, lane);
            } else { MK_TID();
                float* pp = (float*)(ws + OFF_BIG);
                { pg8::Gemm g{(const bf16*)(ws + OFF_PB + li * PB_SZ), (const bf16*)(ws + OFF_WPP + li * WPP_SZ), NPR, D, PLE};
                  pg8::StaticOrder S; S.init(NPR, D, G, bid); pg8::EpiStoreF32 E{pp};
                  pg8::gemm_phase<pg8::EpiStoreF32, pg8::StaticOrder, true, true>(lds, g, S, E, tid); }
                { int tid2 = tid; asm volatile("" : "+v"(tid2));
                  pg8::Gemm g{hb, (const bf16*)(ws + OFF_WPG + li * WSQ_SZ), NPR, D, D};
                  pg8::StaticOrder S; S.init(NPR, D, G, bid); pg8::EpiPle E{hbuf, ob, rs1, rs0, pp};
                  pg8::gemm_phase<pg8::EpiPle, pg8::StaticOrder, true, true>(lds, g, S, E, tid2); }
                { int tid3 = tid; asm volatile("" : "+v"(tid3));
                  mini_gemm<1, D>(lds, hb, (const bf16*)(ws + OFF_WPG + li * WSQ_SZ), (const bf16*)(ws + OFF_PB + li * PB_SZ), (const bf16*)(ws + OFF_WPP + li * WPP_SZ), hbuf, ob, rs1, rs0, 0.f, tid3, bid, G); }
            }
        }
#if PROBE_MODE
        if (ph_ + 1 < ph_hi || rep + 1 < nrep) grid.sync();
#else
        if (ph_ + 1 < ph_hi) {
            if (ph_ == 0) grid.sync(); else xcd_barrier(xbar);
#if EXTRA_SYNCS
            for (int es = 0; es < EXTRA_SYNCS; ++es) xcd_barrier(xbar);
#endif
        }
#endif
      }
    }
}

extern "C" void kernel_launch(void* const* d_in, const int* in_sizes, int n_in, void* d_out, int out_size, void* d_ws, size_t ws_size, hipStream_t stream) {
    static int grid = 0;
    if (grid == 0) {
        if (n_in != 26 || (size_t)out_size != OUT_END || ws_size < WS_TOTAL) { fprintf(stderr, "kernel_launch: unexpected shapes (n_in %d out %d ws %zu need %zu); nothing launched\n", n_in, out_size, ws_size, (size_t)WS_TOTAL); grid = -1; return; }
        int dev = 0, cus = 0, per_cu = 0;
        if (hipGetDevice(&dev) != hipSuccess || hipDeviceGetAttribute(&cus, hipDeviceAttributeMultiprocessorCount, dev) != hipSuccess) { grid = -1; return; }
        if (hipFuncSetAttribute((const void*)fwd_kernel, hipFuncAttributeMaxDynamicSharedMemorySize, LDS_BYTES) != hipSuccess) { fprintf(stderr, "kernel_launch: hipFuncSetAttribute failed\n"); grid = -1; return; }
        if (hipOccupancyMaxActiveBlocksPerMultiprocessor(&per_cu, (const void*)fwd_kernel, NWAVES * 64, LDS_BYTES) != hipSuccess || per_cu < 1) per_cu = 1;
        (void)hipGetLastError();
        grid = cus * per_cu;
    }
    if (grid < 0) return;
    if (hipMemsetAsync((char*)d_ws + OFF_CTL, 0, CTL_BYTES, stream) != hipSuccess) { fprintf(stderr, "kernel_launch: memset of the barrier words failed\n"); return; }
    Args a{};
    for (int i = 0; i < 26; ++i) a.in[i] = (const float*)d_in[i];
    a.out = (float*)d_out; a.ws = (unsigned char*)d_ws;
#if MK_N_LAUNCHES == 1
    a.ph_lo = 0; a.ph_hi = NPH;
    void* args[] = {&a};
    hipError_t e = hipLaunchCooperativeKernel((const void*)fwd_kernel, dim3(grid), dim3(NWAVES * 64), args, LDS_BYTES, stream);
    if (e != hipSuccess) fprintf(stderr, "kernel_launch: cooperative launch failed: %s (grid %d)\n", hipGetErrorString(e), grid);
#else
    for (int ph = 0; ph < NPH; ++ph) { a.ph_lo = ph; a.ph_hi = ph + 1; hipLaunchKernelGGL(fwd_kernel, dim3(grid), dim3(NWAVES * 64), LDS_BYTES, stream, a); }
#endif
}
```

Measured before the change: 2.822 ms.

## Split chunked recurrence into per-chunk state increments, parallel state scan, and output phase

Replaces the sequential per-stream chunk scan with three phases. Prep computes each chunk's k^T v state contribution with MFMA into a new workspace buffer. A light elementwise state-scan phase turns those into prefix states. A fully parallel output phase combines the prefix states with intra-chunk attention and the gate. Decode sample processing moves into the prep phase as block-level work, and the epilogue lane-id and bf16 conversion code changes to intrinsics. This raises parallelism but adds a 64MB buffer with extra global traffic and restructures LDS transposes.

```diff
diff --git a/kernel.hip b/kernel.hip
--- a/kernel.hip
+++ b/kernel.hip
@@ -38,7 +38,8 @@
     __device__ __forceinline__ void done(const Unit&) const {}
 };
 
-__device__ __forceinline__ unsigned cvt_pk_bf16(float lo, float hi) { unsigned r; asm volatile("v_cvt_pk_bf16_f32 %0, %1, %2" : "=v"(r) : "v"(lo), "v"(hi)); return r; }
+typedef float f32x2_ __attribute__((ext_vector_type(2))); typedef __bf16 bf16x2_ __attribute__((ext_vector_type(2)));
+__device__ __forceinline__ unsigned cvt_pk_bf16(float lo, float hi) { const f32x2_ v = {lo, hi}; return __builtin_bit_cast(unsigned, __builtin_convertvector(v, bf16x2_)); }
 typedef float f32x2 __attribute__((ext_vector_type(2)));
 typedef unsigned u32x2 __attribute__((ext_vector_type(2)));
 __device__ __forceinline__ float row_scale(const float* rs, int row) {
@@ -52,7 +53,7 @@
     static constexpr bool PERM = true, AFTER_DRAIN = false;
     bf16_t* O; int ldc; const float* rs;
     __device__ __forceinline__ void operator()(const f32x4 (&acc)[2][2][4][2], const Unit& u, int wr, int wc, int fr_, int fq_) const {
-        int ln_ = fr_ + 16 * fq_; asm volatile("" : "+v"(ln_)); const int fr = ln_ & 15, fq = ln_ >> 4;
+        unsigned on_ = ~0u; asm volatile("" : "+s"(on_)); const int ln_ = (int)__builtin_amdgcn_mbcnt_hi(on_, __builtin_amdgcn_mbcnt_lo(on_, 0u)), fr = ln_ & 15, fq = ln_ >> 4; (void)fr_; (void)fq_;
         const int row0 = u.pm * BM + wr * 64 + fr, col0 = u.pn * HALF + wc * 32 + 8 * fq;
 #pragma unroll
         for (int ai = 0; ai < 2; ++ai)
@@ -71,7 +72,7 @@
     static constexpr bool PERM = true, AFTER_DRAIN = false;
     bf16_t* Z; int ldz; const float* rs; float* R; int r_tile;
     __device__ __forceinline__ void operator()(const f32x4 (&acc)[2][2][4][2], const Unit& u, int wr, int wc, int fr_, int fq_) const {
-        int ln_ = fr_ + 16 * fq_; asm volatile("" : "+v"(ln_)); const int fr = ln_ & 15, fq = ln_ >> 4;
+        unsigned on_ = ~0u; asm volatile("" : "+s"(on_)); const int ln_ = (int)__builtin_amdgcn_mbcnt_hi(on_, __builtin_amdgcn_mbcnt_lo(on_, 0u)), fr = ln_ & 15, fq = ln_ >> 4; (void)fr_; (void)fq_;
         const int row0 = u.pm * BM + wr * 64 + fr, col0 = u.pn * BM + wc * 32 + 8 * fq;
         if (u.pn == r_tile) {
             if (wc == 0 && fq < 2) {
@@ -98,7 +99,7 @@
     static constexpr bool PERM = false, AFTER_DRAIN = false;
     float* h; bf16_t* hb; float* rs_out; float alpha;
     __device__ __forceinline__ void operator()(const f32x4 (&acc)[2][2][4][2], const Unit& u, int wr, int wc, int fr_, int fq_) const {
-        int ln_ = fr_ + 16 * fq_; asm volatile("" : "+v"(ln_)); const int fr = ln_ & 15, fq = ln_ >> 4;
+        unsigned on_ = ~0u; asm volatile("" : "+s"(on_)); const int ln_ = (int)__builtin_amdgcn_mbcnt_hi(on_, __builtin_amdgcn_mbcnt_lo(on_, 0u)), fr = ln_ & 15, fq = ln_ >> 4; (void)fr_; (void)fq_;
         const int row0 = u.pm * BM + wr * 64 + fr, col0 = u.pn * BM + wc * 32 + 4 * fq;
 #pragma unroll
         for (int ai = 0; ai < 2; ++ai)
@@ -119,7 +120,7 @@
     static constexpr bool PERM = false, AFTER_DRAIN = false;
     float* O;
     __device__ __forceinline__ void operator()(const f32x4 (&acc)[2][2][4][2], const Unit& u, int wr, int wc, int fr_, int fq_) const {
-        int ln_ = fr_ + 16 * fq_; asm volatile("" : "+v"(ln_)); const int fr = ln_ & 15, fq = ln_ >> 4;
+        unsigned on_ = ~0u; asm volatile("" : "+s"(on_)); const int ln_ = (int)__builtin_amdgcn_mbcnt_hi(on_, __builtin_amdgcn_mbcnt_lo(on_, 0u)), fr = ln_ & 15, fq = ln_ >> 4; (void)fr_; (void)fq_;
         const int row0 = u.pm * BM + wr * 64 + fr, col0 = u.pn * BM + wc * 32 + 4 * fq;
 #pragma unroll
         for (int ai = 0; ai < 2; ++ai)
@@ -135,7 +136,7 @@
     static constexpr bool PERM = false, AFTER_DRAIN = false;
     float* h; bf16_t* hb; const float* rs_in; float* rs_out; const float* pp;
     __device__ __forceinline__ void operator()(const f32x4 (&acc)[2][2][4][2], const Unit& u, int wr, int wc, int fr_, int fq_) const {
-        int ln_ = fr_ + 16 * fq_; asm volatile("" : "+v"(ln_)); const int fr = ln_ & 15, fq = ln_ >> 4;
+        unsigned on_ = ~0u; asm volatile("" : "+s"(on_)); const int ln_ = (int)__builtin_amdgcn_mbcnt_hi(on_, __builtin_amdgcn_mbcnt_lo(on_, 0u)), fr = ln_ & 15, fq = ln_ >> 4; (void)fr_; (void)fq_;
         const int row0 = u.pm * BM + wr * 64 + fr, col0 = u.pn * BM + wc * 32 + 4 * fq;
 #pragma unroll
         for (int ai = 0; ai < 2; ++ai)
@@ -287,7 +288,7 @@
     OFF_WOUT = OFF_WHIN + (size_t)4096 * 1024 * 2, OFF_WPG = OFF_WOUT + 2 * WSQ_SZ, OFF_WPP = OFF_WPG + 2 * WSQ_SZ, OFF_HB = OFF_WPP + 2 * WPP_SZ;
 constexpr size_t HB_SZ = (size_t)M * 1024 * 2;
 constexpr size_t OFF_BIG = OFF_HB + 2 * HB_SZ, OFF_PB = OFF_BIG + (size_t)M * 4096 * 2, PB_SZ = (size_t)M * 256 * 2, OFF_AB = OFF_PB + 2 * PB_SZ,
-    OFF_DB = OFF_AB + (size_t)2048 * 4096 * 2, OFF_RS = OFF_DB + (size_t)2048 * 128 * 4, RS_SZ = (size_t)M * 16 * 4, OFF_R = OFF_RS + 2 * RS_SZ, WS_END = OFF_R + RS_SZ, OFF_CTL = WS_END, CTL_BYTES = 16384, WS_TOTAL = OFF_CTL + CTL_BYTES;
+    OFF_DB = OFF_AB + (size_t)2048 * 4096 * 2, OFF_RS = OFF_DB + (size_t)2048 * 128 * 4, RS_SZ = (size_t)M * 16 * 4, OFF_R = OFF_RS + 2 * RS_SZ, OFF_PSB = OFF_R + RS_SZ, WS_END = OFF_PSB + (size_t)67108864, OFF_CTL = WS_END, CTL_BYTES = 16384, WS_TOTAL = OFF_CTL + CTL_BYTES;
 constexpr size_t OUT_YS = (size_t)NPR * D, OUT_GP = (size_t)M * D, OUT_GS = OUT_GP + 1048576, OUT_HP = OUT_GS + 16777216, OUT_HS = OUT_HP + 1048576, OUT_END = OUT_HS + 16777216;
 
 __device__ __forceinline__ float bf2f(unsigned short u) { return __uint_as_float((unsigned)u << 16); }
@@ -309,8 +310,16 @@
     if (mode == 1) { const int pn = n0 >> 8, within = n0 & 255, half = within >> 7, j = within & 127; src0 = half * FF + 128 * pn + j; }
     if (mode == 2) { valid = nvalid - n0; valid = valid < 0 ? 0 : (valid > 32 ? 32 : valid); }
     const int c = lane & 31;
-#pragma unroll
-    for (int i = 0; i < 32; ++i) { const int kk = 2 * i + (lane >> 5); float v = 0.f; if (c < valid) v = W[(size_t)(k0 + kk) * Nsrc + src0 + c]; if (sk) v *= sk[k0 + kk]; scr[kk * 33 + c] = v; }
+    const float* wp = W + (size_t)(k0 + (lane >> 5)) * Nsrc + src0 + c;
+#pragma unroll
+    for (int i0 = 0; i0 < 32; i0 += 16) {
+        float v[16];
+#pragma unroll
+        for (int i = 0; i < 16; ++i) v[i] = (c < valid) ? wp[(size_t)(2 * (i0 + i)) * Nsrc] : 0.f;
+        __builtin_amdgcn_sched_barrier(0);
+#pragma unroll
+        for (int i = 0; i < 16; ++i) { const int kk = 2 * (i0 + i) + (lane >> 5); scr[kk * 33 + c] = sk ? v[i] * sk[k0 + kk] : v[i]; }
+    }
     LDS_WAIT();
     const int ch = lane & 7;
 #pragma unroll
@@ -371,10 +380,10 @@
     static constexpr int H = HG ? 8 : 4, DV = HG ? 128 : 256, LDZ = HG ? 4096 : 3328, KC = HG ? 1024 : 512, VC = HG ? 2048 : 1024, GC = HG ? 3072 : 2048, VR = DV / 64, NVG = DV / 16, NVR = DV / 64;
     static constexpr float scale = HG ? 1.0f : 0.08838834764831845f;
 };
-template <bool HG> __device__ __forceinline__ void prep_phase(LAS unsigned char* lds, bf16* Z, const float* R, const float* wup, const float* bgk, const float* lowb, bf16* AB, float* DBUF, int tid, int bid, int G) {
-    typedef MX<HG> C; constexpr int H = C::H, DV = C::DV, LDZ = C::LDZ, KC = C::KC, VC = C::VC, VR = C::VR, VP = DV + 8, QP = 136;
+template <bool HG> __device__ __forceinline__ void prep_phase(LAS unsigned char* lds, bf16* Z, const float* R, const float* wup, const float* bgk, const float* lowb, bf16* AB, float* DBUF, bf16* PB, int tid, int bid, int G) {
+    typedef MX<HG> C; constexpr int H = C::H, DV = C::DV, LDZ = C::LDZ, KC = C::KC, VC = C::VC, VR = C::VR, QP = 136, TP = 72, NG = DV / 128, NGV = DV / 16;
     LAS float* gl = (LAS float*)lds; LAS float* segs = (LAS float*)(lds + 32768);
-    LAS bf16* qe_s = (LAS bf16*)(lds + 34816); LAS bf16* kn_s = (LAS bf16*)(lds + 52224); LAS bf16* kd_s = (LAS bf16*)(lds + 69632); LAS bf16* v_s = (LAS bf16*)(lds + 87040);
+    LAS bf16* qe_s = (LAS bf16*)(lds + 34816); LAS bf16* kn_s = (LAS bf16*)(lds + 52224); LAS bf16* kdT_s = (LAS bf16*)(lds + 69632); LAS bf16* vT_s = (LAS bf16*)(lds + 88064);
     const int t = tid >> 3, cs = tid & 7, j0 = cs * 16, lane = tid & 63, w = tid >> 6;
     for (int unit = bid; unit < NB * H * NCH; unit += G) {
         const int n = unit % NCH, bh = unit / NCH, h = bh % H, b = bh / H;
@@ -439,14 +448,16 @@
             *(v4u*)qp = o0; *(v4u*)(qp + 8) = o1; *(LAS v4u*)(qe_s + t * QP + j0) = o0; *(LAS v4u*)(qe_s + t * QP + j0 + 8) = o1;
             o0.x = pk2(kn[0], kn[1]); o0.y = pk2(kn[2], kn[3]); o0.z = pk2(kn[4], kn[5]); o0.w = pk2(kn[6], kn[7]); o1.x = pk2(kn[8], kn[9]); o1.y = pk2(kn[10], kn[11]); o1.z = pk2(kn[12], kn[13]); o1.w = pk2(kn[14], kn[15]);
             *(LAS v4u*)(kn_s + t * QP + j0) = o0; *(LAS v4u*)(kn_s + t * QP + j0 + 8) = o1;
-            o0.x = pk2(kd[0], kd[1]); o0.y = pk2(kd[2], kd[3]); o0.z = pk2(kd[4], kd[5]); o0.w = pk2(kd[6], kd[7]); o1.x = pk2(kd[8], kd[9]); o1.y = pk2(kd[10], kd[11]); o1.z = pk2(kd[12], kd[13]); o1.w = pk2(kd[14], kd[15]);
-            *(LAS v4u*)(kd_s + t * QP + j0) = o0; *(LAS v4u*)(kd_s + t * QP + j0 + 8) = o1;
+#pragma unroll
+            for (int jj = 0; jj < 16; jj += 2) { const unsigned pw = pk2(kd[jj], kd[jj + 1]); kdT_s[(j0 + jj) * TP + t] = (bf16)(pw & 0xffffu); kdT_s[(j0 + jj + 1) * TP + t] = (bf16)(pw >> 16); }
             if (t == 63) {
 #pragma unroll
                 for (int q = 0; q < 4; ++q) *(f32x4*)(DBUF + (size_t)unit * 128 + j0 + 4 * q) = (f32x4){__expf(bl[4 * q]), __expf(bl[4 * q + 1]), __expf(bl[4 * q + 2]), __expf(bl[4 * q + 3])}; }
             const bf16* vp = Z + m * LDZ + VC + h * DV + cs * (DV / 8);
 #pragma unroll
-            for (int q = 0; q < DV / 64; ++q) *(LAS v4u*)(v_s + t * VP + cs * (DV / 8) + 8 * q) = *(const v4u*)(vp + 8 * q);
+            for (int q = 0; q < DV / 64; ++q) { const v4u x = *(const v4u*)(vp + 8 * q); const unsigned xw[4] = {x.x, x.y, x.z, x.w};
+#pragma unroll
+                for (int e = 0; e < 4; ++e) { const int v = cs * (DV / 8) + 8 * q + 2 * e; vT_s[v * TP + t] = (bf16)(xw[e] & 0xffffu); vT_s[(v + 1) * TP + t] = (bf16)(xw[e] >> 16); } }
         }
         __syncthreads();
         {
@@ -462,134 +473,177 @@
                 *(v2u*)(AB + (size_t)unit * 4096 + tc * 64 + s0) = o; }
         }
         {
-            const int j = tid >> 2, sq = tid & 3; unsigned pw[8];
-#pragma unroll
-            for (int i = 0; i < 8; ++i) pw[i] = (unsigned)kd_s[(16 * sq + 2 * i) * QP + j] | ((unsigned)kd_s[(16 * sq + 2 * i + 1) * QP + j] << 16);
-            bf16* dst = Z + (tok0 + (j >> 1)) * LDZ + KC + h * 128 + (j & 1) * 64 + 16 * sq;
-            *(v4u*)dst = (v4u){pw[0], pw[1], pw[2], pw[3]}; *(v4u*)(dst + 8) = (v4u){pw[4], pw[5], pw[6], pw[7]};
-        }
-        for (int c = tid; c < DV * 4; c += NWAVES * 64) { const int v = c >> 2, sq = c & 3; unsigned pw[8];
-#pragma unroll
-            for (int i = 0; i < 8; ++i) pw[i] = (unsigned)v_s[(16 * sq + 2 * i) * VP + v] | ((unsigned)v_s[(16 * sq + 2 * i + 1) * VP + v] << 16);
+            const int r = lane & 15, quad = lane >> 4;
+#pragma unroll
+            for (int vg = 0; vg < NG; ++vg) { const int gv = w * NG + vg;
+                const bf16x8 b0 = *(const LAS bf16x8*)(vT_s + (16 * gv + r) * TP + 8 * quad), b1 = *(const LAS bf16x8*)(vT_s + (16 * gv + r) * TP + 32 + 8 * quad);
+#pragma unroll
+                for (int kb = 0; kb < 8; ++kb) { const bf16x8 a0 = *(const LAS bf16x8*)(kdT_s + (16 * kb + r) * TP + 8 * quad), a1 = *(const LAS bf16x8*)(kdT_s + (16 * kb + r) * TP + 32 + 8 * quad);
+                    f32x4 c = {0.f, 0.f, 0.f, 0.f}; c = __builtin_amdgcn_mfma_f32_16x16x32_bf16(a0, b0, c, 0, 0, 0); c = __builtin_amdgcn_mfma_f32_16x16x32_bf16(a1, b1, c, 0, 0, 0);
+                    v2u o; o.x = pk2(c[0], c[1]); o.y = pk2(c[2], c[3]);
+                    *(v2u*)(PB + (((size_t)unit * NGV + gv) * 4 + (kb >> 1)) * 512 + lane * 8 + (kb & 1) * 4) = o; } }
+        }
+        for (int c = tid; c < DV * 4; c += NWAVES * 64) { const int v = c >> 2, sq = c & 3;
+            const v4u x0 = *(const LAS v4u*)(vT_s + v * TP + 16 * sq), x1 = *(const LAS v4u*)(vT_s + v * TP + 16 * sq + 8);
             bf16* dst = Z + (tok0 + v / VR) * LDZ + VC + h * DV + (v % VR) * 64 + 16 * sq;
-            *(v4u*)dst = (v4u){pw[0], pw[1], pw[2], pw[3]}; *(v4u*)(dst + 8) = (v4u){pw[4], pw[5], pw[6], pw[7]}; }
-    }
-}
-template <bool HG> __device__ __forceinline__ void scan_stream(const bf16* Z, const bf16* AB, const float* DBUF, bf16* O, float* Sout, int sid, int lane) {
-    typedef MX<HG> C; constexpr int H = C::H, DV = C::DV, LDZ = C::LDZ, KC = C::KC, VC = C::VC, VR = C::VR, NVG = C::NVG;
-    const int vg = sid % NVG, bh = sid / NVG, h = bh % H, b = bh / H, r = lane & 15, quad = lane >> 4;
-    f32x4 S[8];
-#pragma unroll
-    for (int i = 0; i < 8; ++i) S[i] = (f32x4){0.f, 0.f, 0.f, 0.f};
-    const int v = 16 * vg + r;
-    for (int n = 0; n < NCH; ++n) {
-        const int unit = bh * NCH + n; const size_t tok0 = (size_t)b * SEQ + 64 * n;
-        const bf16* vtp = Z + (tok0 + v / VR) * LDZ + VC + h * DV + (v % VR) * 64 + 8 * quad;
-        const bf16x8 vb0 = *(const bf16x8*)vtp, vb1 = *(const bf16x8*)(vtp + 32);
-        v2u qlo[4][4], qhi[4][4]; bf16x8 af[4][2], kf[8][2]; f32x4 dv[8];
-#pragma unroll
-        for (int tb = 0; tb < 4; ++tb) { const bf16* qp = Z + (tok0 + 16 * tb + r) * LDZ + h * 128 + 4 * quad;
+            *(v4u*)dst = x0; *(v4u*)(dst + 8) = x1; }
+    }
+}
+template <bool HG> __device__ __forceinline__ void state_phase(bf16* PSB, const float* DBUF, float* Sout, int gt, int ngt) {
+    typedef MX<HG> C; constexpr int H = C::H, DV = C::DV, NGV = DV / 16, TOTAL = NB * H * NGV * 4 * 64;
+    for (int idx = gt; idx < TOTAL; idx += ngt) {
+        const int lane = idx & 63, ks = (idx >> 6) & 3, gvb = idx >> 8, gv = gvb % NGV, bh = gvb / NGV, quad = lane >> 4, r = lane & 15;
+        f32x4 S0 = {0.f, 0.f, 0.f, 0.f}, S1 = {0.f, 0.f, 0.f, 0.f};
+        bf16* pp = PSB + (((size_t)bh * NCH * NGV + gv) * 4 + ks) * 512 + lane * 8; const float* dp = DBUF + (size_t)bh * NCH * 128 + 32 * ks + 4 * quad;
+        for (int n0 = 0; n0 < NCH; n0 += 8) {
+            v4u p[8]; f32x4 d0[8], d1[8];
+#pragma unroll
+            for (int i = 0; i < 8; ++i) { p[i] = *(const v4u*)(pp + (size_t)(n0 + i) * NGV * 2048); d0[i] = *(const f32x4*)(dp + (n0 + i) * 128); d1[i] = *(const f32x4*)(dp + (n0 + i) * 128 + 16); }
+            __builtin_amdgcn_sched_barrier(0);
+#pragma unroll
+            for (int i = 0; i < 8; ++i) { v4u o; o.x = pk2(S0[0], S0[1]); o.y = pk2(S0[2], S0[3]); o.z = pk2(S1[0], S1[1]); o.w = pk2(S1[2], S1[3]);
+                *(v4u*)(pp + (size_t)(n0 + i) * NGV * 2048) = o;
+                S0 = S0 * d0[i] + (f32x4){bflo(p[i].x), bfhi(p[i].x), bflo(p[i].y), bfhi(p[i].y)}; S1 = S1 * d1[i] + (f32x4){bflo(p[i].z), bfhi(p[i].z), bflo(p[i].w), bfhi(p[i].w)}; }
+        }
+        float* so = Sout + ((size_t)bh * 128 + 32 * ks + 4 * quad) * DV + 16 * gv + r;
+#pragma unroll
+        for (int j = 0; j < 4; ++j) { so[j * DV] = S0[j]; so[(16 + j) * DV] = S1[j]; }
+    }
+}
+template <bool HG> __device__ __forceinline__ void out_phase(LAS unsigned char* lds, const bf16* Z, const bf16* AB, const bf16* PSB, bf16* OG, const float* gn, int tid, int w, int bid, int G) {
+    typedef MX<HG> C; constexpr int H = C::H, DV = C::DV, LDZ = C::LDZ, VC = C::VC, GC = C::GC, VR = C::VR, VW = DV / 8, NG = VW / 16, NGV = DV / 16;
+    const int lane = tid & 63, r = lane & 15, quad = lane >> 4, vbase = w * VW;
+    f32x4 gnv[NG];
+#pragma unroll
+    for (int vg = 0; vg < NG; ++vg) gnv[vg] = *(const f32x4*)(gn + vbase + 16 * vg + 4 * quad);
+    int par = 0;
+    for (int unit = bid; unit < NB * H * NCH; unit += G, par ^= 1) {
+        const int n = unit % NCH, bh = unit / NCH, h = bh % H, b = bh / H; const size_t tok0 = (size_t)b * SEQ + 64 * n;
+        bf16x8 sb[NG][4], vb[NG][2], af[4][2]; v2u qlo[4][4], qhi[4][4], gq[NG][4];
+#pragma unroll
+        for (int vg = 0; vg < NG; ++vg) { const int gv = w * NG + vg, v = vbase + 16 * vg + r;
+#pragma unroll
+            for (int ks = 0; ks < 4; ++ks) sb[vg][ks] = *(const bf16x8*)(PSB + (((size_t)unit * NGV + gv) * 4 + ks) * 512 + lane * 8);
+            const bf16* vtp = Z + (tok0 + v / VR) * LDZ + VC + h * DV + (v % VR) * 64 + 8 * quad; vb[vg][0] = *(const bf16x8*)vtp; vb[vg][1] = *(const bf16x8*)(vtp + 32); }
+#pragma unroll
+        for (int tb = 0; tb < 4; ++tb) { const bf16* zr = Z + (tok0 + 16 * tb + r) * LDZ; const bf16* qp = zr + h * 128 + 4 * quad;
 #pragma unroll
             for (int ks = 0; ks < 4; ++ks) { qlo[tb][ks] = *(const v2u*)(qp + 32 * ks); qhi[tb][ks] = *(const v2u*)(qp + 32 * ks + 16); }
-            const bf16* ap = AB + (size_t)unit * 4096 + (16 * tb + r) * 64 + 8 * quad;
-            af[tb][0] = *(const bf16x8*)ap; af[tb][1] = *(const bf16x8*)(ap + 32); }
+            const bf16* ap = AB + (size_t)unit * 4096 + (16 * tb + r) * 64 + 8 * quad; af[tb][0] = *(const bf16x8*)ap; af[tb][1] = *(const bf16x8*)(ap + 32);
+#pragma unroll
+            for (int vg = 0; vg < NG; ++vg) gq[vg][tb] = *(const v2u*)(zr + GC + h * DV + vbase + 16 * vg + 4 * quad); }
         __builtin_amdgcn_sched_barrier(0);
-        bf16x8 sb[4];
-#pragma unroll
-        for (int ks = 0; ks < 4; ++ks) { v4u p; p.x = pk2(S[2 * ks][0], S[2 * ks][1]); p.y = pk2(S[2 * ks][2], S[2 * ks][3]); p.z = pk2(S[2 * ks + 1][0], S[2 * ks + 1][1]); p.w = pk2(S[2 * ks + 1][2], S[2 * ks + 1][3]);
-            sb[ks] = __builtin_bit_cast(bf16x8, p); }
-        f32x4 o[4];
-#pragma unroll
-        for (int tb = 0; tb < 4; ++tb) { o[tb] = (f32x4){0.f, 0.f, 0.f, 0.f};
-#pragma unroll
-            for (int ks = 0; ks < 4; ++ks)
-                o[tb] = __builtin_amdgcn_mfma_f32_16x16x32_bf16(__builtin_bit_cast(bf16x8, ((v4u){qlo[tb][ks].x, qlo[tb][ks].y, qhi[tb][ks].x, qhi[tb][ks].y})), sb[ks], o[tb], 0, 0, 0);
-            o[tb] = __builtin_amdgcn_mfma_f32_16x16x32_bf16(af[tb][0], vb0, o[tb], 0, 0, 0);
-            o[tb] = __builtin_amdgcn_mfma_f32_16x16x32_bf16(af[tb][1], vb1, o[tb], 0, 0, 0); }
-        __builtin_amdgcn_sched_barrier(0);
-#pragma unroll
-        for (int kb = 0; kb < 8; ++kb) { const int k = 16 * kb + r; const bf16* kp = Z + (tok0 + (k >> 1)) * LDZ + KC + h * 128 + (k & 1) * 64 + 8 * quad;
-            kf[kb][0] = *(const bf16x8*)kp; kf[kb][1] = *(const bf16x8*)(kp + 32); }
-#pragma unroll
-        for (int kb = 0; kb < 8; ++kb) dv[kb] = *(const f32x4*)(DBUF + (size_t)unit * 128 + 16 * kb + 4 * quad);
-        __builtin_amdgcn_sched_barrier(0);
-#pragma unroll
-        for (int tb = 0; tb < 4; ++tb) { bf16* op = O + (tok0 + 16 * tb + 4 * quad) * 1024 + h * DV + 16 * vg + r;
-            const unsigned p01 = pk2(o[tb][0], o[tb][1]), p23 = pk2(o[tb][2], o[tb][3]);
-            op[0] = (bf16)(p01 & 0xffffu); op[1024] = (bf16)(p01 >> 16); op[2048] = (bf16)(p23 & 0xffffu); op[3072] = (bf16)(p23 >> 16); }
-#pragma unroll
-        for (int kb = 0; kb < 8; ++kb) { S[kb] = S[kb] * dv[kb];
-            S[kb] = __builtin_amdgcn_mfma_f32_16x16x32_bf16(kf[kb][0], vb0, S[kb], 0, 0, 0);
-            S[kb] = __builtin_amdgcn_mfma_f32_16x16x32_bf16(kf[kb][1], vb1, S[kb], 0, 0, 0); }
-    }
-#pragma unroll
-    for (int kb = 0; kb < 8; ++kb)
-#pragma unroll
-        for (int j = 0; j < 4; ++j) Sout[((size_t)bh * 128 + 16 * kb + 4 * quad + j) * DV + v] = S[kb][j];
-}
-template <bool HG> __device__ __forceinline__ void sample_unit(LAS float* wl, const bf16* Z, const float* R, const float* wup, const float* bgk, const float* lowb, const float* S0, float* Sout, bf16* O, int u, int lane) {
-    typedef MX<HG> C; constexpr int H = C::H, DV = C::DV, LDZ = C::LDZ, KC = C::KC, VC = C::VC, NVR = C::NVR;
-    const int vr = u % NVR, bh = u / NVR, h = bh % H, b = bh / H; const size_t m0 = (size_t)NPR + 4 * b;
-    float pa[10];
-#pragma unroll
-    for (int i = 0; i < 10; ++i) pa[i] = 0.f;
-#pragma unroll
-    for (int kk = 0; kk < 2; ++kk) { const int k = lane + 64 * kk, hk = h * 128 + k; float g[4], q[4], kv[4];
-#pragma unroll
-        for (int t = 0; t < 4; ++t) { const bf16* zr = Z + (m0 + t) * LDZ; q[t] = bf2f(zr[hk]); const float kz = bf2f(zr[KC + hk]);
-            if constexpr (!HG) { float x = bgk[hk];
-#pragma unroll
-                for (int i = 0; i < 16; ++i) x += R[(m0 + t) * 16 + i] * wup[i * 512 + hk];
-                g[t] = logsig(x) * (1.0f / 16.0f); kv[t] = kz;
-            } else { const float x0 = lowb[hk], x1 = lowb[1024 + hk]; const float a = logsig(x1 - x0), b2 = logsig(x0 - x1) + logsig(kz), mx = fmaxf(a, b2);
-                g[t] = mx + __logf(1.0f + __expf(-fabsf(a - b2))); kv[t] = sigm(x0 - x1) * sigm(-kz); q[t] = q[t] * sigm(q[t]); } }
-        float bb[4]; bb[0] = g[0]; bb[1] = bb[0] + g[1]; bb[2] = bb[1] + g[2]; bb[3] = bb[2] + g[3];
-        float qe[4], kn[4];
-#pragma unroll
-        for (int t = 0; t < 4; ++t) { qe[t] = q[t] * __expf(bb[t]) * C::scale; kn[t] = kv[t] * __expf(-bb[t]); wl[k * 12 + t] = qe[t]; wl[k * 12 + 4 + t] = kv[t] * __expf(bb[3] - bb[t]); }
-        wl[k * 12 + 8] = __expf(bb[3]);
-        int idx = 0;
-#pragma unroll
-        for (int t = 0; t < 4; ++t)
-#pragma unroll
-            for (int s = 0; s <= t; ++s) pa[idx++] += qe[t] * kn[s];
-    }
-#pragma unroll
-    for (int i = 0; i < 10; ++i) pa[i] = wave_sum(pa[i]);
-    float vv[4], o[4];
-#pragma unroll
-    for (int s = 0; s < 4; ++s) vv[s] = bf2f(Z[(m0 + s) * LDZ + VC + h * DV + 64 * vr + lane]);
-    { int idx = 0;
-#pragma unroll
-        for (int t = 0; t < 4; ++t) { o[t] = 0.f;
-#pragma unroll
-            for (int s = 0; s <= t; ++s) o[t] += pa[idx++] * vv[s]; } }
+        f32x4 o[NG][4];
+#pragma unroll
+        for (int vg = 0; vg < NG; ++vg)
+#pragma unroll
+            for (int tb = 0; tb < 4; ++tb) o[vg][tb] = (f32x4){0.f, 0.f, 0.f, 0.f};
+#pragma unroll
+        for (int ks = 0; ks < 4; ++ks)
+#pragma unroll
+            for (int tb = 0; tb < 4; ++tb) { const bf16x8 qf = __builtin_bit_cast(bf16x8, ((v4u){qlo[tb][ks].x, qlo[tb][ks].y, qhi[tb][ks].x, qhi[tb][ks].y}));
+#pragma unroll
+                for (int vg = 0; vg < NG; ++vg) o[vg][tb] = __builtin_amdgcn_mfma_f32_16x16x32_bf16(sb[vg][ks], qf, o[vg][tb], 0, 0, 0); }
+#pragma unroll
+        for (int js = 0; js < 2; ++js)
+#pragma unroll
+            for (int tb = 0; tb < 4; ++tb)
+#pragma unroll
+                for (int vg = 0; vg < NG; ++vg) o[vg][tb] = __builtin_amdgcn_mfma_f32_16x16x32_bf16(vb[vg][js], af[tb][js], o[vg][tb], 0, 0, 0);
+        LAS float* ssb = (LAS float*)(lds + par * 2048);
+#pragma unroll
+        for (int tb = 0; tb < 4; ++tb) { float p = 0.f;
+#pragma unroll
+            for (int vg = 0; vg < NG; ++vg) p += (o[vg][tb][0] * o[vg][tb][0] + o[vg][tb][1] * o[vg][tb][1]) + (o[vg][tb][2] * o[vg][tb][2] + o[vg][tb][3] * o[vg][tb][3]);
+            p += __shfl_xor(p, 16); p += __shfl_xor(p, 32);
+            if (quad == 0) ssb[(16 * tb + r) * 8 + w] = p; }
+        __syncthreads();
+#pragma unroll
+        for (int tb = 0; tb < 4; ++tb) { const f32x4 s0 = *(const LAS f32x4*)(ssb + (16 * tb + r) * 8), s1 = *(const LAS f32x4*)(ssb + (16 * tb + r) * 8 + 4);
+            const float tot = ((s0[0] + s0[1]) + (s0[2] + s0[3])) + ((s1[0] + s1[1]) + (s1[2] + s1[3])); const float rinv = rsqrtf(tot * (1.0f / DV) + 1e-6f);
+#pragma unroll
+            for (int vg = 0; vg < NG; ++vg) { const float g0 = bflo(gq[vg][tb].x), g1 = bfhi(gq[vg][tb].x), g2 = bflo(gq[vg][tb].y), g3 = bfhi(gq[vg][tb].y);
+                const f32x4 y = o[vg][tb] * rinv * gnv[vg]; v2u pw; pw.x = pk2(y[0] * g0 * sigm(g0), y[1] * g1 * sigm(g1)); pw.y = pk2(y[2] * g2 * sigm(g2), y[3] * g3 * sigm(g3));
+                *(v2u*)(OG + (tok0 + 16 * tb + r) * 1024 + h * DV + vbase + 16 * vg + 4 * quad) = pw; } }
+    }
+}
+template <bool HG> __device__ __forceinline__ void sample_block(LAS unsigned char* lds, const bf16* Z, const float* R, const float* wup, const float* bgk, const float* lowb, const float* gn, const float* S0, float* Sout, bf16* OG, int bh, int tid, int w) {
+    typedef MX<HG> C; constexpr int H = C::H, DV = C::DV, LDZ = C::LDZ, KC = C::KC, VC = C::VC, GC = C::GC, E = DV / 64;
+    const int lane = tid & 63, kk = lane >> 2, t = lane & 3, k = 16 * w + kk, h = bh % H, b = bh / H, hk = h * 128 + k; const size_t m0 = (size_t)NPR + 4 * b;
+    LAS float* tab = (LAS float*)lds + w * 192; LAS float* pas = (LAS float*)(lds + 6144); LAS float* red = (LAS float*)(lds + 8192);
+    const float* sp = S0 + ((size_t)bh * 128 + 16 * w) * DV + E * lane; float* dp = Sout + ((size_t)bh * 128 + 16 * w) * DV + E * lane;
+    float s0[16][E];
+#pragma unroll
+    for (int i = 0; i < 16; ++i) {
+        if constexpr (E == 4) { const f32x4 x = *(const f32x4*)(sp + (size_t)i * DV); s0[i][0] = x[0]; s0[i][1] = x[1]; s0[i][2] = x[2]; s0[i][3] = x[3]; }
+        else { const v2u x = *(const v2u*)(sp + (size_t)i * DV); s0[i][0] = __uint_as_float(x.x); s0[i][1] = __uint_as_float(x.y); } }
+    float vv[4][E];
+#pragma unroll
+    for (int s = 0; s < 4; ++s) { const bf16* zv = Z + (m0 + s) * LDZ + VC + h * DV + E * lane;
+        if constexpr (E == 4) { const v2u x = *(const v2u*)zv; vv[s][0] = bflo(x.x); vv[s][1] = bfhi(x.x); vv[s][2] = bflo(x.y); vv[s][3] = bfhi(x.y); }
+        else { const unsigned x = *(const unsigned*)zv; vv[s][0] = bflo(x); vv[s][1] = bfhi(x); } }
+    const bf16* zr = Z + (m0 + t) * LDZ; float q = bf2f(zr[hk]); const float kz = bf2f(zr[KC + hk]); float g, kv;
+    if constexpr (!HG) { float x = bgk[hk];
+#pragma unroll
+        for (int i = 0; i < 16; ++i) x += R[(m0 + t) * 16 + i] * wup[i * 512 + hk];
+        g = logsig(x) * (1.0f / 16.0f); kv = kz;
+    } else { const float x0 = lowb[hk], x1 = lowb[1024 + hk]; const float a = logsig(x1 - x0), b2 = logsig(x0 - x1) + logsig(kz), mx = fmaxf(a, b2);
+        g = mx + __logf(1.0f + __expf(-fabsf(a - b2))); kv = sigm(x0 - x1) * sigm(-kz); q = q * sigm(q); }
+    const int l0 = lane & ~3;
+    const float g0 = __shfl(g, l0), g1 = __shfl(g, l0 + 1), g2 = __shfl(g, l0 + 2), g3 = __shfl(g, l0 + 3);
+    const float b3 = ((g0 + g1) + g2) + g3, bt = t == 0 ? g0 : (t == 1 ? g0 + g1 : (t == 2 ? (g0 + g1) + g2 : b3));
+    const float qe = q * __expf(bt) * C::scale, kn = kv * __expf(-bt), kd = kv * __expf(b3 - bt);
+    tab[kk * 12 + t] = qe; tab[kk * 12 + 4 + t] = kd; if (t == 0) tab[kk * 12 + 8] = __expf(b3);
+    {
+        float p[4];
+#pragma unroll
+        for (int s = 0; s < 4; ++s) { p[s] = qe * __shfl(kn, l0 + s);
+            p[s] += __shfl_xor(p[s], 4); p[s] += __shfl_xor(p[s], 8); p[s] += __shfl_xor(p[s], 16); p[s] += __shfl_xor(p[s], 32); }
+        if (lane < 4) *(LAS f32x4*)(pas + w * 16 + 4 * lane) = (f32x4){p[0], p[1], p[2], p[3]};
+    }
     LDS_WAIT();
-    const float* sp = S0 + ((size_t)bh * 128) * DV + 64 * vr + lane; float* dp = Sout + ((size_t)bh * 128) * DV + 64 * vr + lane;
-#pragma unroll 8
-    for (int k = 0; k < 128; ++k) { const float s0 = sp[(size_t)k * DV]; const f32x4 q4 = *(const LAS f32x4*)(wl + k * 12), k4 = *(const LAS f32x4*)(wl + k * 12 + 4); const float d = wl[k * 12 + 8];
-        o[0] += q4[0] * s0; o[1] += q4[1] * s0; o[2] += q4[2] * s0; o[3] += q4[3] * s0;
-        dp[(size_t)k * DV] = d * s0 + ((k4[0] * vv[0] + k4[1] * vv[1]) + (k4[2] * vv[2] + k4[3] * vv[3])); }
-#pragma unroll
-    for (int t = 0; t < 4; ++t) O[(m0 + t) * 1024 + h * DV + 64 * vr + lane] = (bf16)(pk2(o[t], 0.f) & 0xffffu);
-    LDS_WAIT();
-}
-template <bool HG> __device__ __forceinline__ void gate_phase(const bf16* Z, bf16* O, const float* gn, int gw, int ngw, int lane) {
-    typedef MX<HG> C; constexpr int H = C::H, DV = C::DV, LDZ = C::LDZ, GC = C::GC, E = DV / 64;
-    for (int task = gw; task < M * H; task += ngw) { const int m = task / H, h = task % H;
-        bf16* op = O + (size_t)m * 1024 + h * DV + E * lane; const bf16* gp = Z + (size_t)m * LDZ + GC + h * DV + E * lane;
-        float x[E], g[E];
-        if constexpr (E == 4) { const v2u xo = *(const v2u*)op, go = *(const v2u*)gp; x[0] = bflo(xo.x); x[1] = bfhi(xo.x); x[2] = bflo(xo.y); x[3] = bfhi(xo.y); g[0] = bflo(go.x); g[1] = bfhi(go.x); g[2] = bflo(go.y); g[3] = bfhi(go.y); }
-        else { const unsigned xo = *(const unsigned*)op, go = *(const unsigned*)gp; x[0] = bflo(xo); x[1] = bfhi(xo); g[0] = bflo(go); g[1] = bfhi(go); }
+    float o[4][E];
+#pragma unroll
+    for (int tt = 0; tt < 4; ++tt)
+#pragma unroll
+        for (int e = 0; e < E; ++e) o[tt][e] = 0.f;
+#pragma unroll
+    for (int i = 0; i < 16; ++i) { const f32x4 q4 = *(const LAS f32x4*)(tab + i * 12), k4 = *(const LAS f32x4*)(tab + i * 12 + 4); const float d = tab[i * 12 + 8]; float sn[E];
+#pragma unroll
+        for (int e = 0; e < E; ++e) { o[0][e] += q4[0] * s0[i][e]; o[1][e] += q4[1] * s0[i][e]; o[2][e] += q4[2] * s0[i][e]; o[3][e] += q4[3] * s0[i][e];
+            sn[e] = d * s0[i][e] + ((k4[0] * vv[0][e] + k4[1] * vv[1][e]) + (k4[2] * vv[2][e] + k4[3] * vv[3][e])); }
+        if constexpr (E == 4) *(f32x4*)(dp + (size_t)i * DV) = (f32x4){sn[0], sn[1], sn[2], sn[3]};
+        else { v2u x; x.x = __float_as_uint(sn[0]); x.y = __float_as_uint(sn[1]); *(v2u*)(dp + (size_t)i * DV) = x; } }
+#pragma unroll
+    for (int tt = 0; tt < 4; ++tt) {
+        if constexpr (E == 4) *(LAS f32x4*)(red + (w * 4 + tt) * DV + 4 * lane) = (f32x4){o[tt][0], o[tt][1], o[tt][2], o[tt][3]};
+        else { red[(w * 4 + tt) * DV + 2 * lane] = o[tt][0]; red[(w * 4 + tt) * DV + 2 * lane + 1] = o[tt][1]; } }
+    __syncthreads();
+    if (w < 4) {
+        float y[E];
+#pragma unroll
+        for (int e = 0; e < E; ++e) y[e] = 0.f;
+#pragma unroll
+        for (int ww = 0; ww < 8; ++ww)
+#pragma unroll
+            for (int e = 0; e < E; ++e) y[e] += red[(ww * 4 + w) * DV + E * lane + e];
+#pragma unroll
+        for (int s = 0; s < 4; ++s) if (s <= w) { float a = 0.f;
+#pragma unroll
+            for (int ww = 0; ww < 8; ++ww) a += pas[ww * 16 + 4 * w + s];
+#pragma unroll
+            for (int e = 0; e < E; ++e) y[e] += a * vv[s][e]; }
         float ss = 0.f;
 #pragma unroll
-        for (int e = 0; e < E; ++e) ss += x[e] * x[e];
+        for (int e = 0; e < E; ++e) ss += y[e] * y[e];
         ss = wave_sum(ss); const float rinv = rsqrtf(ss * (1.0f / DV) + 1e-6f);
-        float y[E];
-#pragma unroll
-        for (int e = 0; e < E; ++e) y[e] = x[e] * rinv * gn[E * lane + e] * (g[e] * sigm(g[e]));
-        if constexpr (E == 4) { v2u w; w.x = pk2(y[0], y[1]); w.y = pk2(y[2], y[3]); *(v2u*)op = w; } else { *(unsigned*)op = pk2(y[0], y[1]); }
-    }
+        const bf16* zg = Z + (m0 + w) * LDZ + GC + h * DV + E * lane; bf16* op = OG + (m0 + w) * 1024 + h * DV + E * lane; float gg[E];
+        if constexpr (E == 4) { const v2u x = *(const v2u*)zg; gg[0] = bflo(x.x); gg[1] = bfhi(x.x); gg[2] = bflo(x.y); gg[3] = bfhi(x.y); } else { const unsigned x = *(const unsigned*)zg; gg[0] = bflo(x); gg[1] = bfhi(x); }
+#pragma unroll
+        for (int e = 0; e < E; ++e) y[e] = y[e] * rinv * gn[E * lane + e] * (gg[e] * sigm(gg[e]));
+        if constexpr (E == 4) { v2u pw; pw.x = pk2(y[0], y[1]); pw.y = pk2(y[2], y[3]); *(v2u*)op = pw; } else { *(unsigned*)op = pk2(y[0], y[1]); }
+    }
+    __syncthreads();
 }
 template <int NKS> __device__ __forceinline__ void mini_acc(f32x4 (&acc)[2][4], const bf16* ap, size_t lda, const bf16* bp, size_t ldb) {
 #pragma unroll
@@ -770,7 +824,8 @@
                 else { const int f = k == 8; g = pg8::Gemm{big, (const bf16*)(ws + OFF_WDN + (li * 2 + f) * WDN_SZ), M, D, FF}; alpha = 0.5f; rso = rs1; }
                 g.M = NPR; pg8::StaticOrder S; S.init(NPR, D, G, bid); pg8::EpiResid E{hbuf, hb, rso, alpha};
                 pg8::gemm_phase<pg8::EpiResid, pg8::StaticOrder, true, true>(lds, g, S, E, tid);
-                int tid2 = tid; asm volatile("" : "+v"(tid2));
+                unsigned ones2_ = ~0u; asm volatile("" : "+s"(ones2_));
+                const int tid2 = wave * 64 + (int)__builtin_amdgcn_mbcnt_hi(ones2_, __builtin_amdgcn_mbcnt_lo(ones2_, 0u));
                 if (k == 6) mini_gemm<0, D>(lds, g.A, g.Bt, nullptr, nullptr, hbuf, hb, nullptr, rso, alpha, tid2, bid, G);
                 else mini_gemm<0, FF>(lds, g.A, g.Bt, nullptr, nullptr, hbuf, hb, nullptr, rso, alpha, tid2, bid, G);
             } else if (k == 2) { MK_TID();
@@ -778,33 +833,31 @@
                 pg8::StaticOrder S; S.init(M, N, G, bid); pg8::EpiZ E{big, N, rs1, Rb, li ? -1 : 12};
                 pg8::gemm_phase<pg8::EpiZ, pg8::StaticOrder, true, true>(lds, g, S, E, tid);
             } else if (k == 3) { MK_TID();
-                if (li == 0) prep_phase<false>(lds, big, Rb, ap->in[11], ap->in[12], ap->in[18], (bf16*)(ws + OFF_AB), (float*)(ws + OFF_DB), tid, bid, G);
-                else prep_phase<true>(lds, big, Rb, ap->in[11], ap->in[12], ap->in[18], (bf16*)(ws + OFF_AB), (float*)(ws + OFF_DB), tid, bid, G);
+                if (li == 0) prep_phase<false>(lds, big, Rb, ap->in[11], ap->in[12], ap->in[18], (bf16*)(ws + OFF_AB), (float*)(ws + OFF_DB), (bf16*)(ws + OFF_PSB), tid, bid, G);
+                else prep_phase<true>(lds, big, Rb, ap->in[11], ap->in[12], ap->in[18], (bf16*)(ws + OFF_AB), (float*)(ws + OFF_DB), (bf16*)(ws + OFF_PSB), tid, bid, G);
+                __syncthreads();
+                for (int rp_ = 0; rp_ < (PROBE_MODE == 6 ? 2 : 1); ++rp_)
+                for (int u = bid; u < DB * (li ? 8 : 4); u += G) {
+                    if (li == 0) sample_block<false>(lds, big, Rb, ap->in[11], ap->in[12], ap->in[18], ap->in[13], ap->in[2], hbuf + OUT_GS, ob, u, tid, wave);
+                    else sample_block<true>(lds, big, Rb, ap->in[11], ap->in[12], ap->in[18], ap->in[16], ap->in[3], hbuf + OUT_HS, ob, u, tid, wave);
+                }
             } else if (k == 4) { MK_TID();
-                if (wave < 2) {
-                    for (int sid = bid * 2 + wave; sid < 512; sid += G * 2) {
-                        if (li == 0) scan_stream<false>(big, (const bf16*)(ws + OFF_AB), (const float*)(ws + OFF_DB), ob, hbuf + OUT_GP, sid, lane);
-                        else scan_stream<true>(big, (const bf16*)(ws + OFF_AB), (const float*)(ws + OFF_DB), ob, hbuf + OUT_HP, sid, lane);
-                    }
-                } else {
-                    LAS float* wl = (LAS float*)(lds + wave * 8192);
-                    for (int u = bid * 6 + (wave - 2); u < 2048; u += G * 6) {
-                        if (li == 0) sample_unit<false>(wl, big, Rb, ap->in[11], ap->in[12], ap->in[18], ap->in[2], hbuf + OUT_GS, ob, u, lane);
-                        else sample_unit<true>(wl, big, Rb, ap->in[11], ap->in[12], ap->in[18], ap->in[3], hbuf + OUT_HS, ob, u, lane);
-                    }
-                }
+                const int gt = bid * (NWAVES * 64) + tid, ngt = G * NWAVES * 64;
+                if (li == 0) state_phase<false>((bf16*)(ws + OFF_PSB), (const float*)(ws + OFF_DB), hbuf + OUT_GP, gt, ngt);
+                else state_phase<true>((bf16*)(ws + OFF_PSB), (const float*)(ws + OFF_DB), hbuf + OUT_HP, gt, ngt);
             } else if (k == 5) { MK_TID();
-                if (li == 0) gate_phase<false>(big, ob, ap->in[13], gw, NGW, lane); else gate_phase<true>(big, ob, ap->in[16], gw, NGW, lane);
+                if (li == 0) out_phase<false>(lds, big, (const bf16*)(ws + OFF_AB), (const bf16*)(ws + OFF_PSB), ob, ap->in[13], tid, wave, bid, G);
+                else out_phase<true>(lds, big, (const bf16*)(ws + OFF_AB), (const bf16*)(ws + OFF_PSB), ob, ap->in[16], tid, wave, bid, G);
             } else { MK_TID();
                 float* pp = (float*)(ws + OFF_BIG);
                 { pg8::Gemm g{(const bf16*)(ws + OFF_PB + li * PB_SZ), (const bf16*)(ws + OFF_WPP + li * WPP_SZ), NPR, D, PLE};
                   pg8::StaticOrder S; S.init(NPR, D, G, bid); pg8::EpiStoreF32 E{pp};
                   pg8::gemm_phase<pg8::EpiStoreF32, pg8::StaticOrder, true, true>(lds, g, S, E, tid); }
-                { int tid2 = tid; asm volatile("" : "+v"(tid2));
+                { unsigned ones2_ = ~0u; asm volatile("" : "+s"(ones2_)); const int tid2 = wave * 64 + (int)__builtin_amdgcn_mbcnt_hi(ones2_, __builtin_amdgcn_mbcnt_lo(ones2_, 0u));
                   pg8::Gemm g{hb, (const bf16*)(ws + OFF_WPG + li * WSQ_SZ), NPR, D, D};
                   pg8::StaticOrder S; S.init(NPR, D, G, bid); pg8::EpiPle E{hbuf, ob, rs1, rs0, pp};
                   pg8::gemm_phase<pg8::EpiPle, pg8::StaticOrder, true, true>(lds, g, S, E, tid2); }
-                { int tid3 = tid; asm volatile("" : "+v"(tid3));
+                { unsigned ones3_ = ~0u; asm volatile("" : "+s"(ones3_)); const int tid3 = wave * 64 + (int)__builtin_amdgcn_mbcnt_hi(ones3_, __builtin_amdgcn_mbcnt_lo(ones3_, 0u));
                   mini_gemm<1, D>(lds, hb, (const bf16*)(ws + OFF_WPG + li * WSQ_SZ), (const bf16*)(ws + OFF_PB + li * PB_SZ), (const bf16*)(ws + OFF_WPP + li * WPP_SZ), hbuf, ob, rs1, rs0, 0.f, tid3, bid, G); }
             }
         }
```

Measured after the change: 2.515 ms. 1.12x faster.
